# Optimization experiments

Hardware: AMD Instinct MI355X
Metric: run time of the kernel (lower is better)

## Reference

```python
"""Hybrid decoder residual block (1 layer), causal.

Sub-layer 1 (token mixing): parallel branches on the same normalised, adaLN-modulated input.
  branch A: multi-scale retention (RetNet), chunkwise-recurrent form.
  branch B: dilated sliding-window softmax attention (LongNet mixture of dilations) with rotary,
            head groups (128,1), (512,4), (2048,16), groups combined by softmax denominators.
  One combined input projection feeds all head groups of both mixers; each branch is projected
  to D_MODEL, merged with per-channel sigmoid gates (one per branch), then one output projection.
Sub-layer 2 (channel mixing): gated MLP with a causal depthwise conv (width 3) before the activation.
Every sub-layer: RMSNorm -> adaLN shift/scale -> sub-layer -> RMSNorm -> adaLN gate -> residual add.

Inputs: x (BATCH, SEQ, D_MODEL) f32, c (BATCH, D_MODEL) f32, positions (BATCH, SEQ) int32,
        learned parameters stacked with a leading DEPTH axis.
Output: (BATCH, SEQ, D_MODEL).
"""
import jax, jax.numpy as jnp
from jax import lax
import numpy as np

D_MODEL = 2048
BATCH = 4
SEQ = 8192
DEPTH = 1

RET_HEADS = 8
RET_QK_DIM = 256
RET_V_DIM = 512
RET_CHUNK = 128
ATT_GROUPS = ((128, 1), (512, 4), (2048, 16))
ATT_HEADS_PER_GROUP = 6
ATT_HEAD_DIM = 128
ATT_BLOCK = 128
ROPE_THETA = 10000.0
D_FF = 5632
CONV_WIDTH = 3
NORM_EPS = 1e-6

N_ATT_GROUPS = len(ATT_GROUPS)
RET_QK_W = RET_HEADS * RET_QK_DIM
RET_V_W = RET_HEADS * RET_V_DIM
ATT_HEADS = N_ATT_GROUPS * ATT_HEADS_PER_GROUP
ATT_W = ATT_HEADS * ATT_HEAD_DIM
IN_PROJ_SIZES = (RET_QK_W, RET_QK_W, RET_V_W, RET_V_W, ATT_W, ATT_W, ATT_W)
IN_PROJ_W = sum(IN_PROJ_SIZES)
N_BRANCHES = 2


def rms_norm(x, gain):
    xf = x.astype(jnp.float32)
    y = xf * lax.rsqrt(jnp.mean(xf * xf, axis=-1, keepdims=True) + NORM_EPS)
    return (y * gain.astype(jnp.float32)).astype(x.dtype)


def modulate(h, shift, scale):
    return h * (1.0 + scale[:, None, :]) + shift[:, None, :]


def rotary(t, positions):
    d = t.shape[-1]
    inv_freq = ROPE_THETA ** (-jnp.arange(0, d, 2, dtype=jnp.float32) / d)
    ang = positions.astype(jnp.float32)[:, :, None] * inv_freq
    cos = jnp.cos(ang)[:, :, None, :]
    sin = jnp.sin(ang)[:, :, None, :]
    tf = t.astype(jnp.float32)
    t1, t2 = tf[..., : d // 2], tf[..., d // 2:]
    out = jnp.concatenate([t1 * cos - t2 * sin, t2 * cos + t1 * sin], axis=-1)
    return out.astype(t.dtype)


def in_projection(h, w_in):
    proj = h @ w_in
    return jnp.split(proj, list(np.cumsum(IN_PROJ_SIZES)[:-1]), axis=-1)


def retention_chunkwise(q, k, v):
    """Multi-scale retention, chunkwise recurrent form.
    q, k: (B, S, H, dk) (already rotated), v: (B, S, H, dv) -> (B, S, H, dv) float32."""
    B, S, H, dk = q.shape
    dv = v.shape[-1]
    C = RET_CHUNK
    N = S // C
    qf = q.astype(jnp.float32)
    kf = k.astype(jnp.float32) * (dk ** -0.5)
    vf = v.astype(jnp.float32)
    log_gamma = jnp.log1p(-jnp.exp2(-5.0 - jnp.arange(H, dtype=jnp.float32)))
    idx = jnp.arange(C, dtype=jnp.float32)
    dist = idx[:, None] - idx[None, :]
    decay_mat = jnp.where(dist[None] >= 0,
                          jnp.exp(jnp.maximum(dist, 0.0)[None] * log_gamma[:, None, None]), 0.0)
    xi = jnp.exp((idx[None, :] + 1.0) * log_gamma[:, None])
    zeta = jnp.exp((C - 1.0 - idx[None, :]) * log_gamma[:, None])
    gamma_c = jnp.exp(C * log_gamma)

    def to_chunks(t):
        return t.reshape(B, N, C, H, t.shape[-1]).transpose(1, 0, 3, 2, 4)

    def step(state, inp):
        qc, kc, vc = inp
        scores = jnp.einsum('bhid,bhjd->bhij', qc, kc) * decay_mat
        inner = jnp.einsum('bhij,bhjv->bhiv', scores, vc)
        cross = jnp.einsum('bhid,bhdv->bhiv', qc, state) * xi[None, :, :, None]
        new_state = state * gamma_c[None, :, None, None] + jnp.einsum(
            'bhjd,bhjv->bhdv', kc, vc * zeta[None, :, :, None])
        return new_state, inner + cross

    state0 = jnp.zeros((B, H, dk, dv), jnp.float32)
    _, out = lax.scan(step, state0, (to_chunks(qf), to_chunks(kf), to_chunks(vf)))
    return out.transpose(1, 0, 3, 2, 4).reshape(B, S, H, dv)


def dilated_window_attention(q, k, v, window, dilation):
    """Causal dilated sliding-window attention for one head group.
    Query t attends to t, t-r, t-2r, ..., t-window (r = dilation). Keys are gathered by stride:
    the sequence is split into r stride classes, in which the pattern is a contiguous causal band
    of span window/r, swept in blocks of ATT_BLOCK queries against the current and previous block.
    q, k, v: (B, S, H, dh). Returns out (B, S, H, dh) and log softmax denominator (B, S, H)."""
    B, S, H, dh = q.shape
    span = window // dilation
    L = ATT_BLOCK
    assert span <= L
    n = S // dilation
    nb = -(-n // L)
    n_pad = nb * L

    def to_classes(t):
        t = t.reshape(B, n, dilation, H, dh).transpose(0, 2, 3, 1, 4)
        t = jnp.pad(t, ((0, 0), (0, 0), (0, 0), (0, n_pad - n), (0, 0)))
        return t.reshape(B, dilation, H, nb, L, dh)

    def with_prev_block(t):
        prev = jnp.pad(t[:, :, :, :-1], ((0, 0), (0, 0), (0, 0), (1, 0), (0, 0), (0, 0)))
        return jnp.concatenate([prev, t], axis=4)

    qb = to_classes(q)
    kw = with_prev_block(to_classes(k))
    vw = with_prev_block(to_classes(v))
    s = jnp.einsum('brhnqd,brhnkd->brhnqk', qb, kw).astype(jnp.float32) * (dh ** -0.5)
    iq = jnp.arange(L)[:, None]
    ik = jnp.arange(2 * L)[None, :]
    blk = jnp.arange(nb)[:, None, None]
    dist = L + iq - ik
    kpos = blk * L - L + ik
    valid = (dist >= 0) & (dist <= span) & (kpos >= 0)
    s = jnp.where(valid, s, -jnp.inf)
    m = jnp.max(s, axis=-1, keepdims=True)
    p = jnp.exp(s - m)
    denom = jnp.sum(p, axis=-1, keepdims=True)
    o = jnp.einsum('brhnqk,brhnkd->brhnqd', p, vw.astype(jnp.float32)) / denom
    lse = (m + jnp.log(denom))[..., 0]
    o = o.reshape(B, dilation, H, n_pad, dh)[:, :, :, :n].transpose(0, 3, 1, 2, 4).reshape(B, S, H, dh)
    lse = lse.reshape(B, dilation, H, n_pad)[..., :n].transpose(0, 3, 1, 2).reshape(B, S, H)
    return o.astype(q.dtype), lse


def hybrid_mixer(h, positions, w_in, ret_norm_gain, w_ret_out, w_att_out,
                 w_branch_gate, b_branch_gate, w_mix_out):
    B, S, _ = h.shape
    rq, rk, rv, rg, aq, ak, av = in_projection(h, w_in)

    rq = rotary(rq.reshape(B, S, RET_HEADS, RET_QK_DIM), positions)
    rk = rotary(rk.reshape(B, S, RET_HEADS, RET_QK_DIM), positions)
    rv = rv.reshape(B, S, RET_HEADS, RET_V_DIM)
    ret = retention_chunkwise(rq, rk, rv)
    ret = ret * lax.rsqrt(jnp.mean(ret * ret, axis=-1, keepdims=True) + NORM_EPS)
    ret = (ret * ret_norm_gain.astype(jnp.float32)).astype(h.dtype).reshape(B, S, RET_V_W)
    y_ret = (jax.nn.silu(rg) * ret) @ w_ret_out

    aq = rotary(aq.reshape(B, S, ATT_HEADS, ATT_HEAD_DIM), positions)
    ak = rotary(ak.reshape(B, S, ATT_HEADS, ATT_HEAD_DIM), positions)
    av = av.reshape(B, S, ATT_HEADS, ATT_HEAD_DIM)
    outs, lses = [], []
    for g, (window, dilation) in enumerate(ATT_GROUPS):
        sl = slice(g * ATT_HEADS_PER_GROUP, (g + 1) * ATT_HEADS_PER_GROUP)
        o, lse = dilated_window_attention(aq[:, :, sl], ak[:, :, sl], av[:, :, sl], window, dilation)
        outs.append(o)
        lses.append(lse)
    alpha = jax.nn.softmax(jnp.stack(lses, axis=0), axis=0)
    att = jnp.concatenate([outs[g] * alpha[g][..., None].astype(h.dtype) for g in range(N_ATT_GROUPS)],
                          axis=2).reshape(B, S, ATT_W)
    y_att = att @ w_att_out

    gates = jax.nn.sigmoid(h @ w_branch_gate + b_branch_gate)
    g_ret, g_att = jnp.split(gates, N_BRANCHES, axis=-1)
    return (g_ret * y_ret + g_att * y_att) @ w_mix_out


def conv_ffn(h, w_ffn_up, conv_w, conv_b, w_ffn_down):
    S = h.shape[1]
    up = h @ w_ffn_up
    a, b = jnp.split(up, 2, axis=-1)
    a_pad = jnp.pad(a, ((0, 0), (CONV_WIDTH - 1, 0), (0, 0)))
    a_conv = conv_b
    for j in range(CONV_WIDTH):
        start = CONV_WIDTH - 1 - j
        a_conv = a_conv + conv_w[j] * a_pad[:, start:start + S]
    return (jax.nn.gelu(a_conv, approximate=True) * b) @ w_ffn_down


def setup_inputs(seed: int = 0) -> dict:
    key = jax.random.key(seed)
    ks = jax.random.split(key, 20)
    f32 = jnp.float32

    def nrm(k, shape, fan_in, mult=1.0):
        return jax.random.normal(k, shape, f32) * (mult * fan_in ** -0.5)

    def gain(k, shape):
        return 1.0 + 0.05 * jax.random.normal(k, shape, f32)

    return {
        "x": jax.random.normal(ks[0], (BATCH, SEQ, D_MODEL), f32),
        "c": jax.random.normal(ks[1], (BATCH, D_MODEL), f32),
        "positions": jnp.broadcast_to(jnp.arange(SEQ, dtype=jnp.int32)[None, :], (BATCH, SEQ)),
        "w_ada": nrm(ks[2], (DEPTH, D_MODEL, 6 * D_MODEL), D_MODEL, 0.5),
        "b_ada": 0.01 * jax.random.normal(ks[3], (DEPTH, 6 * D_MODEL), f32),
        "g_pre_mix": gain(ks[4], (DEPTH, D_MODEL)),
        "w_in": nrm(ks[5], (DEPTH, D_MODEL, IN_PROJ_W), D_MODEL),
        "ret_norm_gain": gain(ks[6], (DEPTH, RET_HEADS, RET_V_DIM)),
        "w_ret_out": nrm(ks[7], (DEPTH, RET_V_W, D_MODEL), RET_V_W),
        "w_att_out": nrm(ks[8], (DEPTH, ATT_W, D_MODEL), ATT_W),
        "w_branch_gate": nrm(ks[9], (DEPTH, D_MODEL, N_BRANCHES * D_MODEL), D_MODEL),
        "b_branch_gate": 0.01 * jax.random.normal(ks[10], (DEPTH, N_BRANCHES * D_MODEL), f32),
        "w_mix_out": nrm(ks[11], (DEPTH, D_MODEL, D_MODEL), D_MODEL),
        "g_post_mix": gain(ks[12], (DEPTH, D_MODEL)),
        "g_pre_ffn": gain(ks[13], (DEPTH, D_MODEL)),
        "w_ffn_up": nrm(ks[14], (DEPTH, D_MODEL, 2 * D_FF), D_MODEL),
        "conv_w": nrm(ks[15], (DEPTH, CONV_WIDTH, D_FF), CONV_WIDTH),
        "conv_b": 0.01 * jax.random.normal(ks[16], (DEPTH, D_FF), f32),
        "w_ffn_down": nrm(ks[17], (DEPTH, D_FF, D_MODEL), D_FF),
        "g_post_ffn": gain(ks[18], (DEPTH, D_MODEL)),
    }


def reference(x, c, positions, w_ada, b_ada, g_pre_mix, w_in, ret_norm_gain, w_ret_out, w_att_out,
              w_branch_gate, b_branch_gate, w_mix_out, g_post_mix, g_pre_ffn, w_ffn_up, conv_w,
              conv_b, w_ffn_down, g_post_ffn):
    cond = jax.nn.silu(c)
    for l in range(DEPTH):
        ada = cond @ w_ada[l] + b_ada[l]
        sh_m, sc_m, gt_m, sh_f, sc_f, gt_f = jnp.split(ada, 6, axis=-1)
        h = modulate(rms_norm(x, g_pre_mix[l]), sh_m, sc_m)
        y = hybrid_mixer(h, positions, w_in[l], ret_norm_gain[l], w_ret_out[l], w_att_out[l],
                         w_branch_gate[l], b_branch_gate[l], w_mix_out[l])
        x = x + gt_m[:, None, :] * rms_norm(y, g_post_mix[l])
        h = modulate(rms_norm(x, g_pre_ffn[l]), sh_f, sc_f)
        y = conv_ffn(h, w_ffn_up[l], conv_w[l], conv_b[l], w_ffn_down[l])
        x = x + gt_f[:, None, :] * rms_norm(y, g_post_ffn[l])
    return x
```

## Files before the change

### kernel.hip

```cpp
#include <hip/hip_runtime.h>
#include <hip/hip_cooperative_groups.h>
#include <cstdio>
#include <cstdint>
namespace cg = cooperative_groups;

#define DI __device__ __forceinline__
#define LAS __attribute__((address_space(3)))
typedef unsigned short bf16_t;
typedef short bf16x8 __attribute__((ext_vector_type(8)));
typedef short s16x4 __attribute__((ext_vector_type(4)));
typedef float f32x4 __attribute__((ext_vector_type(4)));
typedef unsigned u32x4 __attribute__((ext_vector_type(4)));
typedef unsigned u32x2 __attribute__((ext_vector_type(2)));

#ifndef PHMASK
#define PHMASK 0xFFFF
#endif
#ifndef N_LAUNCH_PER_PHASE
#define N_LAUNCH_PER_PHASE 0
#endif

constexpr int T_TOK = 32768, DM = 2048, SEQ = 8192, NB = 4;
constexpr int FF = 5632;
constexpr int LDS_BYTES = 131072;
constexpr size_t MiB = 1u << 20;
constexpr size_t WS_ADA = 0;
constexpr size_t WS_LSE = 1 * MiB;
constexpr size_t WS_RETSS = 4 * MiB;
constexpr size_t WS_WUP = 12 * MiB;
constexpr size_t WS_WDOWN = 56 * MiB;
constexpr size_t WS_WIN = 78 * MiB;
constexpr size_t WS_WGATE = 153 * MiB;
constexpr size_t WS_WRET = 169 * MiB;
constexpr size_t WS_WATT = 185 * MiB;
constexpr size_t WS_WMIX = 194 * MiB;
constexpr size_t WS_H = 206 * MiB;
constexpr size_t WS_RQ = 334 * MiB;
constexpr size_t WS_RK = 462 * MiB;
constexpr size_t WS_AQ = 590 * MiB;
constexpr size_t WS_AK = 734 * MiB;
constexpr size_t WS_AV = 878 * MiB;
constexpr size_t WS_GATES = 334 * MiB;
constexpr size_t WS_U = 734 * MiB;
constexpr size_t WS_U2 = 206 * MiB;
constexpr size_t WS_Y = 334 * MiB;
constexpr size_t WS_H2 = 78 * MiB;
constexpr size_t WS_A = 206 * MiB;
constexpr size_t WS_ACT = 558 * MiB;
constexpr size_t WS_Y2 = 78 * MiB;
constexpr size_t WS_END = 1022 * MiB;

struct Params {
    const float *x, *c; const int* pos;
    const float *w_ada, *b_ada, *g_pre_mix, *w_in, *ret_gain, *w_ret_out, *w_att_out, *w_gate, *b_gate, *w_mix, *g_post_mix, *g_pre_ffn, *w_up, *conv_w, *conv_b, *w_down, *g_post_ffn;
    float* out; unsigned char* ws; int ph_lo, ph_hi;
};

typedef __bf16 bf16x2_t __attribute__((ext_vector_type(2)));
DI unsigned cvt_pk_bf16(float lo, float hi) { bf16x2_t v = {(__bf16)lo, (__bf16)hi}; return __builtin_bit_cast(unsigned, v); }
DI float bflo(unsigned w) { return __uint_as_float(w << 16); }
DI float bfhi(unsigned w) { return __uint_as_float(w & 0xffff0000u); }
DI float wave_sum(float v) {
#pragma unroll
    for (int o = 1; o < 64; o <<= 1) v += __shfl_xor(v, o);
    return v;
}
DI float sigmoidf_(float v) { return 1.0f / (1.0f + __expf(-v)); }
DI f32x4 mfma16(bf16x8 a, bf16x8 b, f32x4 c) { return __builtin_amdgcn_mfma_f32_16x16x32_bf16(a, b, c, 0, 0, 0); }
DI s16x4 tr_read(LAS unsigned char* p) { return __builtin_amdgcn_ds_read_tr16_b64_v4i16((LAS s16x4*)p); }
DI bf16x8 tr_read2(LAS unsigned char* p0, LAS unsigned char* p1) { s16x4 lo = tr_read(p0), hi = tr_read(p1); return __builtin_shufflevector(lo, hi, 0, 1, 2, 3, 4, 5, 6, 7); }

namespace pg8 {
constexpr int BM = 256, BK = 64, HALF = 128, HTB = HALF * BK * 2, STAGE_BYTES = 8 * HTB, NXCD = 8, WGM = 8;
DI int lds_byte(int r, int c) { const int st = (r >> 4) * 2 + (c >> 5), rr = r & 15, cc = c & 31, ob = rr * 64 + cc * 2; return st * 1024 + (ob ^ (((ob >> 9) & 1) << 5)); }
DI void stage_rc(int b, int& R, int& C) { const int st = b / 1024, sb = b % 1024, swz = sb ^ (((sb >> 9) & 1) << 5); R = (st >> 1) * 16 + swz / 64; C = (st & 1) * 32 + (swz % 64) / 2; }
struct Unit { int pm, pn; };
struct Gemm { const bf16_t* A; const bf16_t* Bt; int M, N, K; };
struct StaticOrder {
    int nM, nN, nwg, G, c, skip_lo, skip_n;
    DI void init(int M, int N, int G_, int c_, int slo = 1 << 30, int sn = 0) { nM = M / BM; nN = N / BM; nwg = nM * nN; G = G_; c = c_; skip_lo = slo; skip_n = sn; }
    DI bool next(int i, Unit& u) const {
        const long L = (long)i * G + c; if (L >= nwg) return false;
        int wgid = (int)L; { const int q = nwg / NXCD, r = nwg % NXCD, xcd = wgid % NXCD, off = wgid / NXCD; wgid = (xcd < r ? xcd * (q + 1) : r * (q + 1) + (xcd - r) * q) + off; }
        const int nig = WGM * nN, gid = wgid / nig, fm = gid * WGM, gsz = (nM - fm) < WGM ? (nM - fm) : WGM;
        u.pm = fm + ((wgid % nig) % gsz); u.pn = (wgid % nig) / gsz; if (u.pn >= skip_lo) u.pn += skip_n; return true;
    }
};

template <class Epi>
DI void gemm_phase(LAS unsigned char* lds, const Gemm g, const StaticOrder& S, const Epi& E) {
    const int tid = threadIdx.x, wid = __builtin_amdgcn_readfirstlane(tid >> 6), lane = tid & 63, wr = wid >> 2, wc = wid & 3, fr = lane & 15, fq = lane >> 4;
    const int K = g.K, nt = K / BK;
    unsigned voffA[2];
#pragma unroll
    for (int i = 0; i < 2; ++i) { int R, C; stage_rc(tid * 16 + i * 8192, R, C); voffA[i] = (unsigned)(R * K + C) * 2u; }
    const size_t kstep = (size_t)(BK * 2);
    const size_t hstep = (size_t)HALF * K * 2;
    const size_t tstep = 2 * hstep;
    const unsigned ldsw = (unsigned)wid * 1024u;
    const int aoff = lds_byte(wr * 64 + fr, fq * 8), boff = lds_byte(wc * 32 + fr, fq * 8);
#define PG8_SA(b, h) (((b) * 2 + (h)) * HTB)
#define PG8_SB(b, h) ((4 + (b) * 2 + (h)) * HTB)
#define PG8_STAGE(bufoff, gbase) do { _Pragma("unroll") for (int _i = 0; _i < 2; ++_i) \
        __builtin_amdgcn_global_load_lds((const unsigned*)((const char*)(gbase) + voffA[_i]), (LAS unsigned*)(lds + (bufoff) + ldsw + _i * 8192), 16, 0, 0); } while (0)
#define PG8_LDA(dst, b, h) do { _Pragma("unroll") for (int m = 0; m < 4; ++m) _Pragma("unroll") for (int k = 0; k < 2; ++k) dst[m][k] = *(const LAS bf16x8*)(lds + PG8_SA(b, h) + aoff + m * 2048 + k * 1024); } while (0)
#define PG8_LDB(dst, b, h) do { _Pragma("unroll") for (int n = 0; n < 2; ++n) _Pragma("unroll") for (int k = 0; k < 2; ++k) dst[n][k] = *(const LAS bf16x8*)(lds + PG8_SB(b, h) + boff + n * 2048 + k * 1024); } while (0)
#define PG8_MMA(ai, bj, At, Bt) do { __builtin_amdgcn_s_setprio(1); _Pragma("unroll") for (int m = 0; m < 4; ++m) _Pragma("unroll") for (int n = 0; n < 2; ++n) _Pragma("unroll") for (int k = 0; k < 2; ++k) \
        acc[ai][bj][m][n] = __builtin_amdgcn_mfma_f32_16x16x32_bf16(Bt[n][k], At[m][k], acc[ai][bj][m][n], 0, 0, 0); __builtin_amdgcn_s_setprio(0); } while (0)
#define PG8_WAIT_V(n) asm volatile("s_waitcnt vmcnt(" #n ")" ::: "memory")
#define PG8_WAIT_L(n) asm volatile("s_waitcnt lgkmcnt(" #n ")" ::: "memory")
#define PG8_BAR __builtin_amdgcn_s_barrier()
#define PG8_SCHED __builtin_amdgcn_sched_barrier(0)
    Unit cur, nxt; int ui = 0;
    if (!S.next(0, cur)) return;
    f32x4 acc[2][2][4][2];
#pragma unroll
    for (int a = 0; a < 2; ++a)
#pragma unroll
        for (int b = 0; b < 2; ++b)
#pragma unroll
            for (int m = 0; m < 4; ++m)
#pragma unroll
                for (int n = 0; n < 2; ++n) acc[a][b][m][n] = (f32x4){0.f, 0.f, 0.f, 0.f};
    bf16x8 At[4][2], B0[2][2], B1[2][2];
    const char* cA = (const char*)g.A + (size_t)cur.pm * tstep; const char* cB = (const char*)g.Bt + (size_t)cur.pn * tstep;
    PG8_STAGE(PG8_SB(0, 0), cB); PG8_STAGE(PG8_SA(0, 0), cA); PG8_STAGE(PG8_SB(0, 1), cB + hstep); PG8_STAGE(PG8_SA(0, 1), cA + hstep);
    if (wr == 1) PG8_BAR;
    PG8_WAIT_V(4); PG8_BAR;
    PG8_STAGE(PG8_SB(1, 0), cB + kstep); PG8_STAGE(PG8_SA(1, 0), cA + kstep); PG8_STAGE(PG8_SB(1, 1), cB + hstep + kstep);
    PG8_WAIT_V(6); PG8_BAR;
    for (;;) {
        const bool has_next = S.next(ui + 1, nxt);
        const char* nA = has_next ? (const char*)g.A + (size_t)nxt.pm * tstep : cA; const char* nB = has_next ? (const char*)g.Bt + (size_t)nxt.pn * tstep : cB;
        for (int t = 0; t < nt; t += 2) {
            const bool last = (t == nt - 2);
            const char* a1 = cA + (size_t)(t + 1) * kstep;
            const char* a2 = last ? nA : cA + (size_t)(t + 2) * kstep; const char* b2 = last ? nB : cB + (size_t)(t + 2) * kstep;
            const char* a3 = a2 + kstep; const char* b3 = b2 + kstep;
            PG8_LDB(B0, 0, 0); PG8_SCHED; PG8_LDA(At, 0, 0); PG8_STAGE(PG8_SA(1, 1), a1 + hstep);
            PG8_WAIT_L(8); PG8_BAR; PG8_WAIT_L(0); PG8_MMA(0, 0, At, B0); PG8_BAR; PG8_SCHED;
            PG8_LDB(B1, 0, 1); PG8_STAGE(PG8_SB(0, 0), b2);
            PG8_BAR; PG8_WAIT_L(0); PG8_MMA(0, 1, At, B1); PG8_BAR;
            PG8_LDA(At, 0, 1); PG8_STAGE(PG8_SA(0, 0), a2);
            PG8_BAR; PG8_WAIT_L(0); PG8_MMA(1, 0, At, B0); PG8_BAR; PG8_SCHED;
            PG8_STAGE(PG8_SB(0, 1), b2 + hstep);
            PG8_WAIT_V(6); PG8_BAR; PG8_MMA(1, 1, At, B1); PG8_BAR;
            PG8_LDB(B0, 1, 0); PG8_SCHED; PG8_LDA(At, 1, 0); PG8_STAGE(PG8_SA(0, 1), a2 + hstep);
            PG8_WAIT_L(8); PG8_BAR; PG8_WAIT_L(0); PG8_MMA(0, 0, At, B0); PG8_BAR; PG8_SCHED;
            PG8_LDB(B1, 1, 1); PG8_STAGE(PG8_SB(1, 0), b3);
            PG8_BAR; PG8_WAIT_L(0); PG8_MMA(0, 1, At, B1); PG8_BAR;
            PG8_LDA(At, 1, 1); PG8_STAGE(PG8_SA(1, 0), a3);
            PG8_BAR; PG8_WAIT_L(0); PG8_MMA(1, 0, At, B0); PG8_BAR; PG8_SCHED;
            PG8_STAGE(PG8_SB(1, 1), b3 + hstep);
            PG8_WAIT_V(6); PG8_BAR; PG8_MMA(1, 1, At, B1); PG8_BAR;
        }
        E(acc, cur, wr, wc, fr, fq);
        if (!has_next) break;
#pragma unroll
        for (int a = 0; a < 2; ++a)
#pragma unroll
            for (int b = 0; b < 2; ++b)
#pragma unroll
                for (int m = 0; m < 4; ++m)
#pragma unroll
                    for (int n = 0; n < 2; ++n) acc[a][b][m][n] = (f32x4){0.f, 0.f, 0.f, 0.f};
        cur = nxt; cA = nA; cB = nB; ++ui;
    }
    PG8_WAIT_V(0);
    if (wr == 0) PG8_BAR;
    PG8_BAR;
#undef PG8_SA
#undef PG8_SB
#undef PG8_STAGE
#undef PG8_LDA
#undef PG8_LDB
#undef PG8_MMA
#undef PG8_WAIT_V
#undef PG8_WAIT_L
#undef PG8_BAR
#undef PG8_SCHED
}
}
using pg8::Unit;
typedef f32x4 AccT[2][2][4][2];

DI u32x4 pack8(const f32x4& v0, const f32x4& v1) { u32x4 w; w.x = cvt_pk_bf16(v0[0], v0[1]); w.y = cvt_pk_bf16(v0[2], v0[3]); w.z = cvt_pk_bf16(v1[0], v1[1]); w.w = cvt_pk_bf16(v1[2], v1[3]); return w; }

struct EpiStoreBf16 {
    bf16_t* O; int ld;
    DI void operator()(const AccT& acc, const Unit& u, int wr, int wc, int fr, int fq) const {
        const int row0 = u.pm * 256 + wr * 64 + fr, col0 = u.pn * 256 + wc * 32 + 8 * fq;
#pragma unroll
        for (int ai = 0; ai < 2; ++ai)
#pragma unroll
            for (int m = 0; m < 4; ++m) { bf16_t* rowp = O + (size_t)(row0 + ai * 128 + m * 16) * ld + col0;
#pragma unroll
                for (int bj = 0; bj < 2; ++bj) *(u32x4*)(rowp + bj * 128) = pack8(acc[ai][bj][m][0], acc[ai][bj][m][1]); }
    }
};

template <int HD>
DI void rope_store(const AccT& acc, int rowbase, const int* pos, bf16_t* dst, int ld, int c1, int half, int ibase, float scale) {
    float invf[2][4];
#pragma unroll
    for (int n = 0; n < 2; ++n)
#pragma unroll
        for (int j = 0; j < 4; ++j) invf[n][j] = exp2f(-(float)(ibase + 4 * n + j) * (2.0f / HD) * 13.287712379549449f);
#pragma unroll
    for (int ai = 0; ai < 2; ++ai)
#pragma unroll
        for (int m = 0; m < 4; ++m) {
            const int row = rowbase + ai * 128 + m * 16; const float ps = (float)pos[row];
            f32x4 o1[2], o2[2];
#pragma unroll
            for (int n = 0; n < 2; ++n)
#pragma unroll
                for (int j = 0; j < 4; ++j) {
                    const float ang = ps * invf[n][j]; const float rev = __builtin_amdgcn_fractf(ang * 0.15915494309189535f);
                    const float sn = __builtin_amdgcn_sinf(rev), cs = __builtin_amdgcn_cosf(rev);
                    const float t1 = acc[ai][0][m][n][j], t2 = acc[ai][1][m][n][j];
                    o1[n][j] = (t1 * cs - t2 * sn) * scale; o2[n][j] = (t2 * cs + t1 * sn) * scale;
                }
            bf16_t* rowp = dst + (size_t)row * ld + c1;
            *(u32x4*)rowp = pack8(o1[0], o1[1]); *(u32x4*)(rowp + half) = pack8(o2[0], o2[1]);
        }
}

struct EpiInProj {
    bf16_t *rq, *rk, *rv, *aq, *ak, *av; const int* pos;
    DI void operator()(const AccT& acc, const Unit& u, int wr, int wc, int fr, int fq) const {
        const int pn = u.pn, rowbase = u.pm * 256 + wr * 64 + fr;
        if (pn < 16) {
            bf16_t* dst = pn < 8 ? rq : rk; const float scale = pn < 8 ? 1.0f : 0.0625f;
            rope_store<256>(acc, rowbase, pos, dst, 2048, 256 * (pn & 7) + 32 * wc + 8 * fq, 128, 32 * wc + 8 * fq, scale);
        } else if (pn < 32) {
            const int col0 = (pn - 16) * 256 + wc * 32 + 8 * fq;
#pragma unroll
            for (int ai = 0; ai < 2; ++ai)
#pragma unroll
                for (int m = 0; m < 4; ++m) { bf16_t* rowp = rv + (size_t)(rowbase + ai * 128 + m * 16) * 4096 + col0;
#pragma unroll
                    for (int bj = 0; bj < 2; ++bj) *(u32x4*)(rowp + bj * 128) = pack8(acc[ai][bj][m][0], acc[ai][bj][m][1]); }
        } else if (pn < 66) {
            const int q9 = pn - 48; bf16_t* dst = q9 < 9 ? aq : ak; const int t9 = q9 < 9 ? q9 : q9 - 9;
            const int head = 2 * t9 + (wc >> 1), ib = 32 * (wc & 1) + 8 * fq;
            rope_store<128>(acc, rowbase, pos, dst, 2304, head * 128 + ib, 64, ib, 1.0f);
        } else {
            const int col0 = (pn - 66) * 256 + wc * 32 + 8 * fq;
#pragma unroll
            for (int ai = 0; ai < 2; ++ai)
#pragma unroll
                for (int m = 0; m < 4; ++m) { bf16_t* rowp = av + (size_t)(rowbase + ai * 128 + m * 16) * 2304 + col0;
#pragma unroll
                    for (int bj = 0; bj < 2; ++bj) *(u32x4*)(rowp + bj * 128) = pack8(acc[ai][bj][m][0], acc[ai][bj][m][1]); }
        }
    }
};

struct EpiRetGate {
    bf16_t* ret; const float* retss; const float* gain;
    DI void operator()(const AccT& acc, const Unit& u, int wr, int wc, int fr, int fq) const {
        const int rowbase = u.pm * 256 + wr * 64 + fr, head = u.pn >> 1;
#pragma unroll
        for (int ai = 0; ai < 2; ++ai)
#pragma unroll
            for (int m = 0; m < 4; ++m) {
                const int row = rowbase + ai * 128 + m * 16;
                const f32x4 s0 = *(const f32x4*)(retss + ((size_t)row * 8 + head) * 8), s1 = *(const f32x4*)(retss + ((size_t)row * 8 + head) * 8 + 4);
                const float ss = ((s0[0] + s0[1]) + (s0[2] + s0[3])) + ((s1[0] + s1[1]) + (s1[2] + s1[3]));
                const float rs = 1.0f / sqrtf(ss * (1.0f / 512.0f) + 1e-6f);
#pragma unroll
                for (int bj = 0; bj < 2; ++bj) {
                    const int col = u.pn * 256 + bj * 128 + wc * 32 + 8 * fq;
                    bf16_t* pr = ret + (size_t)row * 4096 + col;
                    const u32x4 rr = *(const u32x4*)pr; const f32x4 g0 = *(const f32x4*)(gain + col), g1 = *(const f32x4*)(gain + col + 4);
                    const float rf[8] = {bflo(rr.x), bfhi(rr.x), bflo(rr.y), bfhi(rr.y), bflo(rr.z), bfhi(rr.z), bflo(rr.w), bfhi(rr.w)};
                    f32x4 o0, o1;
#pragma unroll
                    for (int j = 0; j < 4; ++j) {
                        const float a0 = acc[ai][bj][m][0][j], a1 = acc[ai][bj][m][1][j];
                        o0[j] = a0 * sigmoidf_(a0) * (rf[j] * rs * g0[j]); o1[j] = a1 * sigmoidf_(a1) * (rf[4 + j] * rs * g1[j]);
                    }
                    *(u32x4*)pr = pack8(o0, o1);
                }
            }
    }
};

struct EpiGates {
    bf16_t* O; const float* bias;
    DI void operator()(const AccT& acc, const Unit& u, int wr, int wc, int fr, int fq) const {
        const int rowbase = u.pm * 256 + wr * 64 + fr;
#pragma unroll
        for (int bj = 0; bj < 2; ++bj) {
            const int col = u.pn * 256 + bj * 128 + wc * 32 + 8 * fq;
            const f32x4 b0 = *(const f32x4*)(bias + col), b1 = *(const f32x4*)(bias + col + 4);
#pragma unroll
            for (int ai = 0; ai < 2; ++ai)
#pragma unroll
                for (int m = 0; m < 4; ++m) {
                    f32x4 o0, o1;
#pragma unroll
                    for (int j = 0; j < 4; ++j) { o0[j] = sigmoidf_(acc[ai][bj][m][0][j] + b0[j]); o1[j] = sigmoidf_(acc[ai][bj][m][1][j] + b1[j]); }
                    *(u32x4*)(O + (size_t)(rowbase + ai * 128 + m * 16) * 4096 + col) = pack8(o0, o1);
                }
        }
    }
};

struct EpiYRet {
    float* U; const bf16_t* gates;
    DI void operator()(const AccT& acc, const Unit& u, int wr, int wc, int fr, int fq) const {
        const int rowbase = u.pm * 256 + wr * 64 + fr;
#pragma unroll
        for (int ai = 0; ai < 2; ++ai)
#pragma unroll
            for (int m = 0; m < 4; ++m) {
                const int row = rowbase + ai * 128 + m * 16;
#pragma unroll
                for (int bj = 0; bj < 2; ++bj) {
                    const int col = u.pn * 256 + bj * 128 + wc * 32 + 8 * fq;
                    const u32x4 gg = *(const u32x4*)(gates + (size_t)row * 4096 + col);
                    f32x4 o0 = acc[ai][bj][m][0], o1 = acc[ai][bj][m][1];
                    o0[0] *= bflo(gg.x); o0[1] *= bfhi(gg.x); o0[2] *= bflo(gg.y); o0[3] *= bfhi(gg.y);
                    o1[0] *= bflo(gg.z); o1[1] *= bfhi(gg.z); o1[2] *= bflo(gg.w); o1[3] *= bfhi(gg.w);
                    float* pu = U + (size_t)row * 2048 + col; *(f32x4*)pu = o0; *(f32x4*)(pu + 4) = o1;
                }
            }
    }
};

struct EpiYAtt {
    const float* U; const bf16_t* gates; bf16_t* U2;
    DI void operator()(const AccT& acc, const Unit& u, int wr, int wc, int fr, int fq) const {
        const int rowbase = u.pm * 256 + wr * 64 + fr;
#pragma unroll
        for (int ai = 0; ai < 2; ++ai)
#pragma unroll
            for (int m = 0; m < 4; ++m) {
                const int row = rowbase + ai * 128 + m * 16;
#pragma unroll
                for (int bj = 0; bj < 2; ++bj) {
                    const int col = u.pn * 256 + bj * 128 + wc * 32 + 8 * fq;
                    const u32x4 gg = *(const u32x4*)(gates + (size_t)row * 4096 + 2048 + col);
                    const float* pu = U + (size_t)row * 2048 + col; const f32x4 u0 = *(const f32x4*)pu, u1 = *(const f32x4*)(pu + 4);
                    f32x4 o0 = acc[ai][bj][m][0], o1 = acc[ai][bj][m][1];
                    o0[0] = u0[0] + o0[0] * bflo(gg.x); o0[1] = u0[1] + o0[1] * bfhi(gg.x); o0[2] = u0[2] + o0[2] * bflo(gg.y); o0[3] = u0[3] + o0[3] * bfhi(gg.y);
                    o1[0] = u1[0] + o1[0] * bflo(gg.z); o1[1] = u1[1] + o1[1] * bfhi(gg.z); o1[2] = u1[2] + o1[2] * bflo(gg.w); o1[3] = u1[3] + o1[3] * bfhi(gg.w);
                    *(u32x4*)(U2 + (size_t)row * 2048 + col) = pack8(o0, o1);
                }
            }
    }
};

DI float gelu_tanh(float v) {
    const float uu = 0.7978845608028654f * (v + 0.044715f * v * v * v);
    const float e = __expf(2.0f * uu);
    const float th = 1.0f - 2.0f / (e + 1.0f);
    return 0.5f * v * (1.0f + th);
}
struct EpiConvAct {
    const bf16_t* A; bf16_t* ACT; const float* conv_w; const float* conv_b;
    DI void operator()(const AccT& acc, const Unit& u, int wr, int wc, int fr, int fq) const {
        const int rowbase = u.pm * 256 + wr * 64 + fr;
#pragma unroll
        for (int bj = 0; bj < 2; ++bj) {
            const int col = u.pn * 256 + bj * 128 + wc * 32 + 8 * fq;
            float w0[8], w1[8], w2[8], cb[8];
#pragma unroll
            for (int e = 0; e < 8; ++e) { w0[e] = conv_w[col + e]; w1[e] = conv_w[FF + col + e]; w2[e] = conv_w[2 * FF + col + e]; cb[e] = conv_b[col + e]; }
#pragma unroll
            for (int ai = 0; ai < 2; ++ai)
#pragma unroll
                for (int m = 0; m < 4; ++m) {
                    const int row = rowbase + ai * 128 + m * 16; const int s = row & (SEQ - 1);
                    const bf16_t* pa = A + (size_t)row * FF + col;
                    const u32x4 z = {0u, 0u, 0u, 0u};
                    const u32x4 a0 = *(const u32x4*)pa;
                    const u32x4 a1 = s >= 1 ? *(const u32x4*)(pa - FF) : z;
                    const u32x4 a2 = s >= 2 ? *(const u32x4*)(pa - 2 * FF) : z;
                    const float f0[8] = {bflo(a0.x), bfhi(a0.x), bflo(a0.y), bfhi(a0.y), bflo(a0.z), bfhi(a0.z), bflo(a0.w), bfhi(a0.w)};
                    const float f1[8] = {bflo(a1.x), bfhi(a1.x), bflo(a1.y), bfhi(a1.y), bflo(a1.z), bfhi(a1.z), bflo(a1.w), bfhi(a1.w)};
                    const float f2[8] = {bflo(a2.x), bfhi(a2.x), bflo(a2.y), bfhi(a2.y), bflo(a2.z), bfhi(a2.z), bflo(a2.w), bfhi(a2.w)};
                    f32x4 o0, o1;
#pragma unroll
                    for (int j = 0; j < 4; ++j) {
                        const float c0 = cb[j] + w0[j] * f0[j] + w1[j] * f1[j] + w2[j] * f2[j];
                        const float c1 = cb[4 + j] + w0[4 + j] * f0[4 + j] + w1[4 + j] * f1[4 + j] + w2[4 + j] * f2[4 + j];
                        o0[j] = gelu_tanh(c0) * acc[ai][bj][m][0][j]; o1[j] = gelu_tanh(c1) * acc[ai][bj][m][1][j];
                    }
                    *(u32x4*)(ACT + (size_t)row * FF + col) = pack8(o0, o1);
                }
        }
    }
};

DI int invperm32(int c) { return 16 * ((c >> 2) & 1) + 4 * (c >> 3) + (c & 3); }
DI int slot_std(int c) { return (c & ~31) | invperm32(c & 31); }
DI int slot_win(int c) {
    if (c >= 12288 && c < 16896) { const int tc = c & 255, hh = tc >> 7, bj = (tc >> 6) & 1, i64 = tc & 63, x = 64 * hh + i64; return (c & ~255) + 128 * bj + (x & ~31) + invperm32(x & 31); }
    return slot_std(c);
}
DI void transpose_item(const float* W, int K, int N, bf16_t* WT, int mode, LAS float* scr, int item, int lane) {
    const int nblk = N / 32, kb = item / nblk, nb = item % nblk, k0 = 64 * kb, n0 = 32 * nb;
#pragma unroll 8
    for (int i = 0; i < 32; ++i) { const int kk = 2 * i + (lane >> 5); scr[kk * 33 + (lane & 31)] = W[(size_t)(k0 + kk) * N + n0 + (lane & 31)]; }
    asm volatile("s_waitcnt lgkmcnt(0)" ::: "memory");
    const int c = lane & 7;
#pragma unroll
    for (int j = 0; j < 4; ++j) { const int n = (lane >> 3) + 8 * j; const LAS float* s = scr + (8 * c) * 33 + n;
        u32x4 o; o.x = cvt_pk_bf16(s[0 * 33], s[1 * 33]); o.y = cvt_pk_bf16(s[2 * 33], s[3 * 33]); o.z = cvt_pk_bf16(s[4 * 33], s[5 * 33]); o.w = cvt_pk_bf16(s[6 * 33], s[7 * 33]);
        const int drow = mode ? slot_win(n0 + n) : slot_std(n0 + n);
        *(u32x4*)(WT + (size_t)drow * K + k0 + 8 * c) = o; }
    asm volatile("s_waitcnt lgkmcnt(0)" ::: "memory");
}

DI void phase0(const Params& p, LAS unsigned char* lds) {
    const int tid = threadIdx.x, lane = tid & 63, wave = tid >> 6;
    LAS float* sc = (LAS float*)lds;
    LAS float* red = sc + 8192;
    float* ada = (float*)(p.ws + WS_ADA);
    for (int i = tid; i < 8192; i += 512) { const float v = p.c[i]; sc[i] = v / (1.0f + __expf(-v)); }
    __syncthreads();
    for (int cb = blockIdx.x; cb < 256; cb += gridDim.x) {
        if (lane < 48) {
            float a0 = 0.f, a1 = 0.f, a2 = 0.f, a3 = 0.f;
            const float* wp = p.w_ada + (size_t)(256 * wave) * 12288 + 48 * cb + lane;
#pragma unroll 8
            for (int k = 0; k < 256; ++k) { const float wv = wp[(size_t)k * 12288]; const int kk = 256 * wave + k;
                a0 += sc[kk] * wv; a1 += sc[2048 + kk] * wv; a2 += sc[4096 + kk] * wv; a3 += sc[6144 + kk] * wv; }
            red[(wave * 4 + 0) * 48 + lane] = a0; red[(wave * 4 + 1) * 48 + lane] = a1; red[(wave * 4 + 2) * 48 + lane] = a2; red[(wave * 4 + 3) * 48 + lane] = a3;
        }
        __syncthreads();
        if (tid < 192) { const int b = tid / 48, l = tid % 48; float s = 0.f;
#pragma unroll
            for (int w = 0; w < 8; ++w) s += red[(w * 4 + b) * 48 + l];
            ada[b * 12288 + 48 * cb + l] = s + p.b_ada[48 * cb + l]; }
        __syncthreads();
    }
    LAS float* scr = (LAS float*)(lds + 40960 + wave * 8448);
    const int gw = blockIdx.x * 8 + wave, NGW = gridDim.x * 8;
    constexpr int I_IN = (2048 / 64) * (19200 / 32), I_GATE = (2048 / 64) * (4096 / 32), I_RET = (4096 / 64) * (2048 / 32), I_ATT = (2304 / 64) * (2048 / 32),
                  I_MIX = (2048 / 64) * (2048 / 32), I_UP = (2048 / 64) * (11264 / 32), I_DOWN = (5632 / 64) * (2048 / 32);
    constexpr int NITEMS = I_IN + I_GATE + I_RET + I_ATT + I_MIX + I_UP + I_DOWN;
    for (int it = gw; it < NITEMS; it += NGW) {
        int r = it;
        if (r < I_IN) { transpose_item(p.w_in, 2048, 19200, (bf16_t*)(p.ws + WS_WIN), 1, scr, r, lane); continue; } r -= I_IN;
        if (r < I_GATE) { transpose_item(p.w_gate, 2048, 4096, (bf16_t*)(p.ws + WS_WGATE), 0, scr, r, lane); continue; } r -= I_GATE;
        if (r < I_RET) { transpose_item(p.w_ret_out, 4096, 2048, (bf16_t*)(p.ws + WS_WRET), 0, scr, r, lane); continue; } r -= I_RET;
        if (r < I_ATT) { transpose_item(p.w_att_out, 2304, 2048, (bf16_t*)(p.ws + WS_WATT), 0, scr, r, lane); continue; } r -= I_ATT;
        if (r < I_MIX) { transpose_item(p.w_mix, 2048, 2048, (bf16_t*)(p.ws + WS_WMIX), 0, scr, r, lane); continue; } r -= I_MIX;
        if (r < I_UP) { transpose_item(p.w_up, 2048, 11264, (bf16_t*)(p.ws + WS_WUP), 0, scr, r, lane); continue; } r -= I_UP;
        transpose_item(p.w_down, 5632, 2048, (bf16_t*)(p.ws + WS_WDOWN), 0, scr, r, lane);
    }
}

DI void phase_h(const Params& p) {
    const int lane = threadIdx.x & 63, wave = threadIdx.x >> 6;
    const float* ada = (const float*)(p.ws + WS_ADA); bf16_t* H = (bf16_t*)(p.ws + WS_H);
    for (int row = blockIdx.x * 8 + wave; row < T_TOK; row += gridDim.x * 8) {
        const float* xr = p.x + (size_t)row * DM; const int b = row / SEQ;
        f32x4 v[4][2]; float ss = 0.f;
#pragma unroll
        for (int it = 0; it < 4; ++it) { const int col = (it * 64 + lane) * 8; v[it][0] = *(const f32x4*)(xr + col); v[it][1] = *(const f32x4*)(xr + col + 4);
#pragma unroll
            for (int j = 0; j < 4; ++j) ss += v[it][0][j] * v[it][0][j] + v[it][1][j] * v[it][1][j]; }
        const float r = 1.0f / sqrtf(wave_sum(ss) * (1.0f / DM) + 1e-6f);
#pragma unroll
        for (int it = 0; it < 4; ++it) { const int col = (it * 64 + lane) * 8;
            f32x4 o[2];
#pragma unroll
            for (int hh = 0; hh < 2; ++hh) { const f32x4 g = *(const f32x4*)(p.g_pre_mix + col + 4 * hh), sh = *(const f32x4*)(ada + b * 12288 + col + 4 * hh), scl = *(const f32x4*)(ada + b * 12288 + 2048 + col + 4 * hh);
#pragma unroll
                for (int j = 0; j < 4; ++j) o[hh][j] = v[it][hh][j] * r * g[j] * (1.0f + scl[j]) + sh[j]; }
            *(u32x4*)(H + (size_t)row * DM + col) = pack8(o[0], o[1]); }
    }
}

DI void phase_postmix(const Params& p) {
    const int lane = threadIdx.x & 63, wave = threadIdx.x >> 6;
    const float* ada = (const float*)(p.ws + WS_ADA); const bf16_t* Y = (const bf16_t*)(p.ws + WS_Y); bf16_t* H2 = (bf16_t*)(p.ws + WS_H2);
    for (int row = blockIdx.x * 8 + wave; row < T_TOK; row += gridDim.x * 8) {
        const int b = row / SEQ; const float* ab = ada + b * 12288;
        f32x4 y[4][2]; float ss = 0.f;
#pragma unroll
        for (int it = 0; it < 4; ++it) { const int col = (it * 64 + lane) * 8; const u32x4 w = *(const u32x4*)(Y + (size_t)row * DM + col);
            y[it][0] = (f32x4){bflo(w.x), bfhi(w.x), bflo(w.y), bfhi(w.y)}; y[it][1] = (f32x4){bflo(w.z), bfhi(w.z), bflo(w.w), bfhi(w.w)};
#pragma unroll
            for (int j = 0; j < 4; ++j) ss += y[it][0][j] * y[it][0][j] + y[it][1][j] * y[it][1][j]; }
        const float ry = 1.0f / sqrtf(wave_sum(ss) * (1.0f / DM) + 1e-6f);
        float s1 = 0.f;
#pragma unroll
        for (int it = 0; it < 4; ++it) { const int col = (it * 64 + lane) * 8;
#pragma unroll
            for (int hh = 0; hh < 2; ++hh) { const f32x4 xv = *(const f32x4*)(p.x + (size_t)row * DM + col + 4 * hh), g = *(const f32x4*)(p.g_post_mix + col + 4 * hh), gt = *(const f32x4*)(ab + 4096 + col + 4 * hh);
                f32x4 o;
#pragma unroll
                for (int j = 0; j < 4; ++j) { o[j] = xv[j] + gt[j] * (y[it][hh][j] * ry * g[j]); s1 += o[j] * o[j]; }
                y[it][hh] = o; *(f32x4*)(p.out + (size_t)row * DM + col + 4 * hh) = o; } }
        const float r1 = 1.0f / sqrtf(wave_sum(s1) * (1.0f / DM) + 1e-6f);
#pragma unroll
        for (int it = 0; it < 4; ++it) { const int col = (it * 64 + lane) * 8; f32x4 o[2];
#pragma unroll
            for (int hh = 0; hh < 2; ++hh) { const f32x4 g = *(const f32x4*)(p.g_pre_ffn + col + 4 * hh), sh = *(const f32x4*)(ab + 6144 + col + 4 * hh), scl = *(const f32x4*)(ab + 8192 + col + 4 * hh);
#pragma unroll
                for (int j = 0; j < 4; ++j) o[hh][j] = y[it][hh][j] * r1 * g[j] * (1.0f + scl[j]) + sh[j]; }
            *(u32x4*)(H2 + (size_t)row * DM + col) = pack8(o[0], o[1]); }
    }
}

DI void phase_final(const Params& p) {
    const int lane = threadIdx.x & 63, wave = threadIdx.x >> 6;
    const float* ada = (const float*)(p.ws + WS_ADA); const bf16_t* Y = (const bf16_t*)(p.ws + WS_Y2);
    for (int row = blockIdx.x * 8 + wave; row < T_TOK; row += gridDim.x * 8) {
        const int b = row / SEQ; const float* ab = ada + b * 12288;
        f32x4 y[4][2]; float ss = 0.f;
#pragma unroll
        for (int it = 0; it < 4; ++it) { const int col = (it * 64 + lane) * 8; const u32x4 w = *(const u32x4*)(Y + (size_t)row * DM + col);
            y[it][0] = (f32x4){bflo(w.x), bfhi(w.x), bflo(w.y), bfhi(w.y)}; y[it][1] = (f32x4){bflo(w.z), bfhi(w.z), bflo(w.w), bfhi(w.w)};
#pragma unroll
            for (int j = 0; j < 4; ++j) ss += y[it][0][j] * y[it][0][j] + y[it][1][j] * y[it][1][j]; }
        const float ry = 1.0f / sqrtf(wave_sum(ss) * (1.0f / DM) + 1e-6f);
#pragma unroll
        for (int it = 0; it < 4; ++it) { const int col = (it * 64 + lane) * 8;
#pragma unroll
            for (int hh = 0; hh < 2; ++hh) { float* po = p.out + (size_t)row * DM + col + 4 * hh; const f32x4 xv = *(const f32x4*)po, g = *(const f32x4*)(p.g_post_ffn + col + 4 * hh), gt = *(const f32x4*)(ab + 10240 + col + 4 * hh);
                f32x4 o;
#pragma unroll
                for (int j = 0; j < 4; ++j) o[j] = xv[j] + gt[j] * (y[it][hh][j] * ry * g[j]);
                *(f32x4*)po = o; } }
    }
}

DI void phase_alpha(const Params& p) {
    bf16_t* att = (bf16_t*)(p.ws + WS_AQ); const float* lse = (const float*)(p.ws + WS_LSE);
    const size_t total = (size_t)T_TOK * 288, stride = (size_t)gridDim.x * 512;
    for (size_t idx = (size_t)blockIdx.x * 512 + threadIdx.x; idx < total; idx += stride) {
        const int t = (int)(idx / 288), ch = (int)(idx % 288), head = ch >> 4, g = head / 6, j = head - 6 * g;
        const float l0 = lse[(size_t)t * 18 + j], l1 = lse[(size_t)t * 18 + 6 + j], l2 = lse[(size_t)t * 18 + 12 + j];
        const float mm = fmaxf(l0, fmaxf(l1, l2)); const float e0 = __expf(l0 - mm), e1 = __expf(l1 - mm), e2 = __expf(l2 - mm);
        const float al = (g == 0 ? e0 : (g == 1 ? e1 : e2)) / (e0 + e1 + e2);
        u32x4* pa = (u32x4*)(att + (size_t)t * 2304 + ch * 8); const u32x4 w = *pa; u32x4 o;
        o.x = cvt_pk_bf16(bflo(w.x) * al, bfhi(w.x) * al); o.y = cvt_pk_bf16(bflo(w.y) * al, bfhi(w.y) * al);
        o.z = cvt_pk_bf16(bflo(w.z) * al, bfhi(w.z) * al); o.w = cvt_pk_bf16(bflo(w.w) * al, bfhi(w.w) * al);
        *pa = o;
    }
}

DI void phase_retention(const Params& p, LAS unsigned char* lds) {
    const int tid = threadIdx.x, lane = tid & 63, w = tid >> 6, fr = lane & 15, fq = lane >> 4;
    LAS unsigned char* Qs = lds; LAS unsigned char* Ks = lds + 33792; LAS unsigned char* Vs = lds + 67584; LAS unsigned char* St = lds + 76800; LAS unsigned char* Ps = lds + 110592;
    LAS float* red = (LAS float*)(lds + 119808);
    const bf16_t* rq = (const bf16_t*)(p.ws + WS_RQ); const bf16_t* rk = (const bf16_t*)(p.ws + WS_RK); bf16_t* rv = (bf16_t*)p.out; float* retss = (float*)(p.ws + WS_RETSS);
    for (int item = blockIdx.x; item < 256; item += gridDim.x) {
        const int q5 = item >> 3, bh = (item & 7) * 4 + (q5 & 3), slice = q5 >> 2, b = bh >> 3, h = bh & 7;
        const float lg = log1pf(-exp2f(-5.0f - (float)h));
        const float gamma_c = expf(64.0f * lg);
        float xq[4], xk[4];
#pragma unroll
        for (int i = 0; i < 4; ++i) { const int row = (tid + 512 * i) >> 5; xq[i] = expf(lg * (float)(row + 1)); xk[i] = expf(-lg * (float)(row + 1)); }
        const size_t tok0 = (size_t)b * SEQ;
        const bf16_t* qbase = rq + tok0 * 2048 + h * 256 + (tid & 31) * 8; const bf16_t* kbase = rk + tok0 * 2048 + h * 256 + (tid & 31) * 8;
        bf16_t* vbase = rv + tok0 * 4096 + h * 512 + slice * 64;
        u32x4 pq[4], pk[4], pv;
        f32x4 Sreg[2][4];
#pragma unroll
        for (int a = 0; a < 2; ++a)
#pragma unroll
            for (int bb = 0; bb < 4; ++bb) Sreg[a][bb] = (f32x4){0.f, 0.f, 0.f, 0.f};
        for (int i = tid; i < 33792 / 16; i += 512) ((LAS u32x4*)St)[i] = (u32x4){0u, 0u, 0u, 0u};
#define RET_LOAD(c) do { _Pragma("unroll") for (int i = 0; i < 4; ++i) { const int row = (tid + 512 * i) >> 5; \
            pq[i] = *(const u32x4*)(qbase + (size_t)(64 * (c) + row) * 2048); pk[i] = *(const u32x4*)(kbase + (size_t)(64 * (c) + row) * 2048); } \
            pv = *(const u32x4*)(vbase + (size_t)(64 * (c) + (tid >> 3)) * 4096 + (tid & 7) * 8); } while (0)
#define RET_STORE() do { _Pragma("unroll") for (int i = 0; i < 4; ++i) { const int e = tid + 512 * i, row = e >> 5, pc = e & 31; \
            u32x4 o; o.x = cvt_pk_bf16(bflo(pq[i].x) * xq[i], bfhi(pq[i].x) * xq[i]); o.y = cvt_pk_bf16(bflo(pq[i].y) * xq[i], bfhi(pq[i].y) * xq[i]); \
            o.z = cvt_pk_bf16(bflo(pq[i].z) * xq[i], bfhi(pq[i].z) * xq[i]); o.w = cvt_pk_bf16(bflo(pq[i].w) * xq[i], bfhi(pq[i].w) * xq[i]); \
            *(LAS u32x4*)(Qs + row * 528 + pc * 16) = o; \
            o.x = cvt_pk_bf16(bflo(pk[i].x) * xk[i], bfhi(pk[i].x) * xk[i]); o.y = cvt_pk_bf16(bflo(pk[i].y) * xk[i], bfhi(pk[i].y) * xk[i]); \
            o.z = cvt_pk_bf16(bflo(pk[i].z) * xk[i], bfhi(pk[i].z) * xk[i]); o.w = cvt_pk_bf16(bflo(pk[i].w) * xk[i], bfhi(pk[i].w) * xk[i]); \
            *(LAS u32x4*)(Ks + row * 528 + pc * 16) = o; } \
            *(LAS u32x4*)(Vs + (tid >> 3) * 144 + (tid & 7) * 16) = pv; } while (0)
        RET_LOAD(0); RET_STORE();
        __syncthreads();
        for (int c = 0; c < 128; ++c) {
            if (c + 1 < 128) RET_LOAD(c + 1);
            {
                const int jt = w >> 1, it0 = (w & 1) * 2;
                f32x4 sa[2] = {(f32x4){0.f, 0.f, 0.f, 0.f}, (f32x4){0.f, 0.f, 0.f, 0.f}};
#pragma unroll
                for (int ks = 0; ks < 8; ++ks) {
                    const bf16x8 kf = *(const LAS bf16x8*)(Ks + (16 * jt + fr) * 528 + (32 * ks + 8 * fq) * 2);
#pragma unroll
                    for (int t = 0; t < 2; ++t) { const bf16x8 qf = *(const LAS bf16x8*)(Qs + (16 * (it0 + t) + fr) * 528 + (32 * ks + 8 * fq) * 2); sa[t] = mfma16(kf, qf, sa[t]); }
                }
#pragma unroll
                for (int t = 0; t < 2; ++t) { const int iq = 16 * (it0 + t) + fr, jk0 = 16 * jt + 4 * fq;
                    u32x2 o; o.x = cvt_pk_bf16(jk0 + 0 <= iq ? sa[t][0] : 0.f, jk0 + 1 <= iq ? sa[t][1] : 0.f); o.y = cvt_pk_bf16(jk0 + 2 <= iq ? sa[t][2] : 0.f, jk0 + 3 <= iq ? sa[t][3] : 0.f);
                    *(LAS u32x2*)(Ps + iq * 144 + jk0 * 2) = o; }
            }
            {
#pragma unroll
                for (int ks = 0; ks < 2; ++ks) {
                    const int j0 = 32 * ks + 8 * fq + (fr >> 2);
                    bf16x8 kt[2], vf[4];
#pragma unroll
                    for (int dd = 0; dd < 2; ++dd) { LAS unsigned char* a0 = Ks + j0 * 528 + (16 * (2 * w + dd) + 4 * (fr & 3)) * 2; kt[dd] = tr_read2(a0, a0 + 4 * 528); }
#pragma unroll
                    for (int vt = 0; vt < 4; ++vt) { LAS unsigned char* a0 = Vs + j0 * 144 + (16 * vt + 4 * (fr & 3)) * 2; vf[vt] = tr_read2(a0, a0 + 4 * 144); }
#pragma unroll
                    for (int dd = 0; dd < 2; ++dd)
#pragma unroll
                        for (int vt = 0; vt < 4; ++vt) Sreg[dd][vt] = mfma16(kt[dd], vf[vt], Sreg[dd][vt]);
                }
#pragma unroll
                for (int dd = 0; dd < 2; ++dd)
#pragma unroll
                    for (int vt = 0; vt < 4; ++vt) Sreg[dd][vt] *= gamma_c;
            }
            __syncthreads();
            {
                const int vt = w >> 1, it0 = (w & 1) * 2;
                f32x4 oa[2] = {(f32x4){0.f, 0.f, 0.f, 0.f}, (f32x4){0.f, 0.f, 0.f, 0.f}};
#pragma unroll
                for (int ks = 0; ks < 8; ++ks) {
                    const bf16x8 sf = *(const LAS bf16x8*)(St + (16 * vt + fr) * 528 + (32 * ks + 8 * fq) * 2);
#pragma unroll
                    for (int t = 0; t < 2; ++t) { const bf16x8 qf = *(const LAS bf16x8*)(Qs + (16 * (it0 + t) + fr) * 528 + (32 * ks + 8 * fq) * 2); oa[t] = mfma16(sf, qf, oa[t]); }
                }
#pragma unroll
                for (int ks = 0; ks < 2; ++ks) {
                    const int j0 = 32 * ks + 8 * fq + (fr >> 2);
                    LAS unsigned char* a0 = Vs + j0 * 144 + (16 * vt + 4 * (fr & 3)) * 2; const bf16x8 vf = tr_read2(a0, a0 + 4 * 144);
#pragma unroll
                    for (int t = 0; t < 2; ++t) { const bf16x8 pf = *(const LAS bf16x8*)(Ps + (16 * (it0 + t) + fr) * 144 + (32 * ks + 8 * fq) * 2); oa[t] = mfma16(vf, pf, oa[t]); }
                }
#pragma unroll
                for (int t = 0; t < 2; ++t) { const int iq = 16 * (it0 + t) + fr;
                    u32x2 o; o.x = cvt_pk_bf16(oa[t][0], oa[t][1]); o.y = cvt_pk_bf16(oa[t][2], oa[t][3]);
                    *(u32x2*)(vbase + (size_t)(64 * c + iq) * 4096 + 16 * vt + 4 * fq) = o;
                    float ss = (oa[t][0] * oa[t][0] + oa[t][1] * oa[t][1]) + (oa[t][2] * oa[t][2] + oa[t][3] * oa[t][3]);
                    ss += __shfl_xor(ss, 16); ss += __shfl_xor(ss, 32);
                    if (fq == 0) red[iq * 4 + vt] = ss; }
            }
            __syncthreads();
#pragma unroll
            for (int dd = 0; dd < 2; ++dd)
#pragma unroll
                for (int vt = 0; vt < 4; ++vt) { u32x2 o; o.x = cvt_pk_bf16(Sreg[dd][vt][0], Sreg[dd][vt][1]); o.y = cvt_pk_bf16(Sreg[dd][vt][2], Sreg[dd][vt][3]);
                    *(LAS u32x2*)(St + (16 * vt + fr) * 528 + (16 * (2 * w + dd) + 4 * fq) * 2) = o; }
            if (c + 1 < 128) RET_STORE();
            if (tid < 64) retss[((tok0 + 64 * c + tid) * 8 + h) * 8 + slice] = (red[tid * 4 + 0] + red[tid * 4 + 1]) + (red[tid * 4 + 2] + red[tid * 4 + 3]);
            __syncthreads();
        }
#undef RET_LOAD
#undef RET_STORE
    }
}

DI void phase_attention(const Params& p, LAS unsigned char* lds) {
    const int tid = threadIdx.x, lane = tid & 63, w = tid >> 6, fr = lane & 15, fq = lane >> 4;
    LAS unsigned char* Ks = lds; LAS unsigned char* Vs = lds + 52224; LAS unsigned char* Ps = lds + 104448;
    LAS float* mx = (LAS float*)(lds + 130048); LAS float* sm = mx + 128;
    bf16_t* aq = (bf16_t*)(p.ws + WS_AQ); const bf16_t* ak = (const bf16_t*)(p.ws + WS_AK); const bf16_t* av = (const bf16_t*)(p.ws + WS_AV); float* lse = (float*)(p.ws + WS_LSE);
    for (int item = blockIdx.x; item < 9216; item += gridDim.x) {
        const int hf = item & 1; int rest = item >> 1; const int cbk = rest & 63; rest >>= 6; const int head = rest % 18, b = rest / 18;
        const int g = head / 6, rsh = 2 * g, r = 1 << rsh, cls = cbk & (r - 1), nb = cbk >> rsh;
        const int pq0 = nb * 128 + 64 * hf, pk0 = pq0 - 128;
        const size_t tokb = (size_t)b * SEQ;
#pragma unroll
        for (int i = 0; i < 6; ++i) { const int e = tid + 512 * i, row = e >> 4, pc = e & 15; const int pk = pk0 + row; const bool valid = pk >= 0;
            const size_t off = (tokb + (size_t)(valid ? pk : 0) * r + cls) * 2304 + head * 128 + pc * 8;
            u32x4 kv = *(const u32x4*)(ak + off), vv = *(const u32x4*)(av + off);
            if (!valid) { kv = (u32x4){0u, 0u, 0u, 0u}; vv = kv; }
            *(LAS u32x4*)(Ks + row * 272 + pc * 16) = kv; *(LAS u32x4*)(Vs + row * 272 + pc * 16) = vv; }
        const int qt = w & 3, kh = w >> 2, qq = 16 * qt + fr;
        bf16x8 qf[4];
        { const bf16_t* qp = aq + (tokb + (size_t)(pq0 + qq) * r + cls) * 2304 + head * 128 + 8 * fq;
#pragma unroll
          for (int ks = 0; ks < 4; ++ks) qf[ks] = *(const bf16x8*)(qp + 32 * ks); }
        __syncthreads();
        f32x4 sa[6];
#pragma unroll
        for (int kt = 0; kt < 6; ++kt) { sa[kt] = (f32x4){0.f, 0.f, 0.f, 0.f};
#pragma unroll
            for (int ks = 0; ks < 4; ++ks) { const bf16x8 kf = *(const LAS bf16x8*)(Ks + (96 * kh + 16 * kt + fr) * 272 + (32 * ks + 8 * fq) * 2); sa[kt] = mfma16(kf, qf[ks], sa[kt]); } }
        const float sc2 = 0.08838834764831845f * 1.4426950408889634f;
        float mloc = -INFINITY;
#pragma unroll
        for (int kt = 0; kt < 6; ++kt)
#pragma unroll
            for (int j = 0; j < 4; ++j) { const int kk = 96 * kh + 16 * kt + 4 * fq + j; const bool valid = (kk >= qq) && (kk <= qq + 128) && (pk0 + kk >= 0);
                const float s = valid ? sa[kt][j] * sc2 : -INFINITY; sa[kt][j] = s; mloc = fmaxf(mloc, s); }
        mloc = fmaxf(mloc, __shfl_xor(mloc, 16)); mloc = fmaxf(mloc, __shfl_xor(mloc, 32));
        if (fq == 0) mx[kh * 64 + qq] = mloc;
        __syncthreads();
        const float mrow = fmaxf(mx[qq], mx[64 + qq]);
        float lsum = 0.f;
#pragma unroll
        for (int kt = 0; kt < 6; ++kt) { f32x4 pv;
#pragma unroll
            for (int j = 0; j < 4; ++j) { pv[j] = __builtin_amdgcn_exp2f(sa[kt][j] - mrow); lsum += pv[j]; }
            u32x2 o; o.x = cvt_pk_bf16(pv[0], pv[1]); o.y = cvt_pk_bf16(pv[2], pv[3]);
            *(LAS u32x2*)(Ps + qq * 400 + (96 * kh + 16 * kt + 4 * fq) * 2) = o; }
        lsum += __shfl_xor(lsum, 16); lsum += __shfl_xor(lsum, 32);
        if (fq == 0) sm[kh * 64 + qq] = lsum;
        __syncthreads();
        f32x4 oa[4];
#pragma unroll
        for (int t = 0; t < 4; ++t) oa[t] = (f32x4){0.f, 0.f, 0.f, 0.f};
#pragma unroll
        for (int ks = 0; ks < 6; ++ks) {
            const int j0 = 32 * ks + 8 * fq + (fr >> 2);
            LAS unsigned char* a0 = Vs + j0 * 272 + (16 * w + 4 * (fr & 3)) * 2; const bf16x8 vf = tr_read2(a0, a0 + 4 * 272);
#pragma unroll
            for (int t = 0; t < 4; ++t) { const bf16x8 pf = *(const LAS bf16x8*)(Ps + (16 * t + fr) * 400 + (32 * ks + 8 * fq) * 2); oa[t] = mfma16(vf, pf, oa[t]); }
        }
#pragma unroll
        for (int t = 0; t < 4; ++t) { const int q2 = 16 * t + fr; const float l = sm[q2] + sm[64 + q2], inv = 1.0f / l;
            const size_t tok = tokb + (size_t)(pq0 + q2) * r + cls;
            u32x2 o; o.x = cvt_pk_bf16(oa[t][0] * inv, oa[t][1] * inv); o.y = cvt_pk_bf16(oa[t][2] * inv, oa[t][3] * inv);
            *(u32x2*)(aq + tok * 2304 + head * 128 + 16 * w + 4 * fq) = o;
            if (w == 0 && fq == 0) lse[tok * 18 + head] = fmaxf(mx[q2], mx[64 + q2]) * 0.6931471805599453f + logf(l); }
        __syncthreads();
    }
}

constexpr int N_PHASES = 13;
__global__ void __launch_bounds__(512, 2) mega(Params p) {
    extern __shared__ __attribute__((aligned(16))) unsigned char shm[];
    LAS unsigned char* lds = (LAS unsigned char*)shm;
    unsigned char* ws = p.ws;
    const int G = gridDim.x, c = blockIdx.x;
    if (p.ph_lo <= 0 && 0 < p.ph_hi) {
        if (0 > p.ph_lo) cg::this_grid().sync();

#if (PHMASK >> 0) & 1
            phase0(p, lds);
#endif
    }
    if (p.ph_lo <= 1 && 1 < p.ph_hi) {
        if (1 > p.ph_lo) cg::this_grid().sync();

#if (PHMASK >> 1) & 1
            phase_h(p);
#endif
    }
    if (p.ph_lo <= 2 && 2 < p.ph_hi) {
        if (2 > p.ph_lo) cg::this_grid().sync();

#if (PHMASK >> 2) & 1
            pg8::Gemm g{(const bf16_t*)(ws + WS_H), (const bf16_t*)(ws + WS_WIN), T_TOK, 59 * 256, 2048}; pg8::StaticOrder S; S.init(T_TOK, 59 * 256, G, c, 32, 16);
            EpiInProj E{(bf16_t*)(ws + WS_RQ), (bf16_t*)(ws + WS_RK), (bf16_t*)p.out, (bf16_t*)(ws + WS_AQ), (bf16_t*)(ws + WS_AK), (bf16_t*)(ws + WS_AV), p.pos};
            pg8::gemm_phase(lds, g, S, E);
#endif
    }
    if (p.ph_lo <= 3 && 3 < p.ph_hi) {
        if (3 > p.ph_lo) cg::this_grid().sync();

#if (PHMASK >> 3) & 1
            phase_retention(p, lds); __syncthreads();
#endif
#if (PHMASK >> 13) & 1
            phase_attention(p, lds);
#endif
    }
    if (p.ph_lo <= 4 && 4 < p.ph_hi) {
        if (4 > p.ph_lo) cg::this_grid().sync();

#if (PHMASK >> 4) & 1
            { pg8::Gemm g{(const bf16_t*)(ws + WS_H), (const bf16_t*)(ws + WS_WIN) + (size_t)8192 * 2048, T_TOK, 4096, 2048}; pg8::StaticOrder S; S.init(T_TOK, 4096, G, c);
              EpiRetGate E{(bf16_t*)p.out, (const float*)(ws + WS_RETSS), p.ret_gain}; pg8::gemm_phase(lds, g, S, E); }
#endif
#if (PHMASK >> 14) & 1
            { pg8::Gemm g{(const bf16_t*)(ws + WS_H), (const bf16_t*)(ws + WS_WGATE), T_TOK, 4096, 2048}; pg8::StaticOrder S; S.init(T_TOK, 4096, G, c);
              EpiGates E{(bf16_t*)(ws + WS_GATES), p.b_gate}; pg8::gemm_phase(lds, g, S, E); }
#endif
#if (PHMASK >> 15) & 1
            phase_alpha(p);
#endif
    }
    if (p.ph_lo <= 5 && 5 < p.ph_hi) {
        if (5 > p.ph_lo) cg::this_grid().sync();

#if (PHMASK >> 5) & 1
            pg8::Gemm g{(const bf16_t*)p.out, (const bf16_t*)(ws + WS_WRET), T_TOK, 2048, 4096}; pg8::StaticOrder S; S.init(T_TOK, 2048, G, c);
            EpiYRet E{(float*)(ws + WS_U), (const bf16_t*)(ws + WS_GATES)}; pg8::gemm_phase(lds, g, S, E);
#endif
    }
    if (p.ph_lo <= 6 && 6 < p.ph_hi) {
        if (6 > p.ph_lo) cg::this_grid().sync();

#if (PHMASK >> 6) & 1
            pg8::Gemm g{(const bf16_t*)(ws + WS_AQ), (const bf16_t*)(ws + WS_WATT), T_TOK, 2048, 2304}; pg8::StaticOrder S; S.init(T_TOK, 2048, G, c);
            EpiYAtt E{(const float*)(ws + WS_U), (const bf16_t*)(ws + WS_GATES), (bf16_t*)(ws + WS_U2)}; pg8::gemm_phase(lds, g, S, E);
#endif
    }
    if (p.ph_lo <= 7 && 7 < p.ph_hi) {
        if (7 > p.ph_lo) cg::this_grid().sync();

#if (PHMASK >> 7) & 1
            pg8::Gemm g{(const bf16_t*)(ws + WS_U2), (const bf16_t*)(ws + WS_WMIX), T_TOK, 2048, 2048}; pg8::StaticOrder S; S.init(T_TOK, 2048, G, c);
            EpiStoreBf16 E{(bf16_t*)(ws + WS_Y), 2048}; pg8::gemm_phase(lds, g, S, E);
#endif
    }
    if (p.ph_lo <= 8 && 8 < p.ph_hi) {
        if (8 > p.ph_lo) cg::this_grid().sync();

#if (PHMASK >> 8) & 1
            phase_postmix(p);
#endif
    }
    if (p.ph_lo <= 9 && 9 < p.ph_hi) {
        if (9 > p.ph_lo) cg::this_grid().sync();

#if (PHMASK >> 9) & 1
            pg8::Gemm g{(const bf16_t*)(ws + WS_H2), (const bf16_t*)(ws + WS_WUP), T_TOK, FF, 2048}; pg8::StaticOrder S; S.init(T_TOK, FF, G, c);
            EpiStoreBf16 E{(bf16_t*)(ws + WS_A), FF}; pg8::gemm_phase(lds, g, S, E);
#endif
    }
    if (p.ph_lo <= 10 && 10 < p.ph_hi) {
        if (10 > p.ph_lo) cg::this_grid().sync();

#if (PHMASK >> 10) & 1
            pg8::Gemm g{(const bf16_t*)(ws + WS_H2), (const bf16_t*)(ws + WS_WUP) + (size_t)FF * 2048, T_TOK, FF, 2048}; pg8::StaticOrder S; S.init(T_TOK, FF, G, c);
            EpiConvAct E{(const bf16_t*)(ws + WS_A), (bf16_t*)(ws + WS_ACT), p.conv_w, p.conv_b}; pg8::gemm_phase(lds, g, S, E);
#endif
    }
    if (p.ph_lo <= 11 && 11 < p.ph_hi) {
        if (11 > p.ph_lo) cg::this_grid().sync();

#if (PHMASK >> 11) & 1
            pg8::Gemm g{(const bf16_t*)(ws + WS_ACT), (const bf16_t*)(ws + WS_WDOWN), T_TOK, 2048, FF}; pg8::StaticOrder S; S.init(T_TOK, 2048, G, c);
            EpiStoreBf16 E{(bf16_t*)(ws + WS_Y2), 2048}; pg8::gemm_phase(lds, g, S, E);
#endif
    }
    if (p.ph_lo <= 12 && 12 < p.ph_hi) {
        if (12 > p.ph_lo) cg::this_grid().sync();

#if (PHMASK >> 12) & 1
            phase_final(p);
#endif
    }
}

extern "C" void kernel_launch(void* const* d_in, const int* in_sizes, int n_in, void* d_out, int out_size, void* d_ws, size_t ws_size, hipStream_t stream) {
    static int grid = 0;
    if (grid == 0) {
        if (n_in != 20 || ws_size < WS_END) { fprintf(stderr, "kernel_launch: unexpected n_in %d or ws_size %zu (need %zu)\n", n_in, ws_size, (size_t)WS_END); grid = -1; return; }
        int dev = 0, cus = 0, per_cu = 0;
        hipGetDevice(&dev); hipDeviceGetAttribute(&cus, hipDeviceAttributeMultiprocessorCount, dev);
        if (hipFuncSetAttribute((const void*)mega, hipFuncAttributeMaxDynamicSharedMemorySize, LDS_BYTES) != hipSuccess) { fprintf(stderr, "kernel_launch: hipFuncSetAttribute failed\n"); grid = -1; return; }
        if (hipOccupancyMaxActiveBlocksPerMultiprocessor(&per_cu, (const void*)mega, 512, LDS_BYTES) != hipSuccess || per_cu < 1) { fprintf(stderr, "kernel_launch: occupancy query says %d\n", per_cu); per_cu = 1; }
        (void)hipGetLastError();
        grid = cus * 1;
    }
    if (grid < 0) return;
    Params p{};
    p.x = (const float*)d_in[0]; p.c = (const float*)d_in[1]; p.pos = (const int*)d_in[2]; p.w_ada = (const float*)d_in[3]; p.b_ada = (const float*)d_in[4]; p.g_pre_mix = (const float*)d_in[5];
    p.w_in = (const float*)d_in[6]; p.ret_gain = (const float*)d_in[7]; p.w_ret_out = (const float*)d_in[8]; p.w_att_out = (const float*)d_in[9]; p.w_gate = (const float*)d_in[10]; p.b_gate = (const float*)d_in[11];
    p.w_mix = (const float*)d_in[12]; p.g_post_mix = (const float*)d_in[13]; p.g_pre_ffn = (const float*)d_in[14]; p.w_up = (const float*)d_in[15]; p.conv_w = (const float*)d_in[16]; p.conv_b = (const float*)d_in[17];
    p.w_down = (const float*)d_in[18]; p.g_post_ffn = (const float*)d_in[19];
    p.out = (float*)d_out; p.ws = (unsigned char*)d_ws;
#if N_LAUNCH_PER_PHASE
    for (int ph = 0; ph < N_PHASES; ++ph) { p.ph_lo = ph; p.ph_hi = ph + 1; hipLaunchKernelGGL(mega, dim3(grid), dim3(512), LDS_BYTES, stream, p); }
#else
    p.ph_lo = 0; p.ph_hi = N_PHASES;
    void* args[] = {&p};
    hipError_t e = hipLaunchCooperativeKernel((const void*)mega, dim3(grid), dim3(512), args, LDS_BYTES, stream);
    if (e != hipSuccess) fprintf(stderr, "cooperative launch failed: %s (grid %d)\n", hipGetErrorString(e), grid);
#endif
}
```

Measured before the change: 8.071 ms.

## Fuse retention and attention output GEMMs, custom grid barrier, fast-math epilogues

Merges the retention-output and attention-output GEMMs into one two-segment GEMM. The accumulator is scaled by the ratio of the two gates between segments, so the f32 U intermediate and one grid sync go away. Also replaces cooperative-groups grid sync with a hand-written atomic barrier (workspace memset before launch), and switches sigmoid, gelu and rsqrt to hardware exp2/rcp/rsq builtins. It rewrites the alpha phase as one wave per token using shuffles, and restructures retention decay factor computation. The gate-ratio trick divides by the attention gate, which adds a precision risk, and the custom barrier relies on correct memory ordering.

```diff
diff --git a/kernel.hip b/kernel.hip
--- a/kernel.hip
+++ b/kernel.hip
@@ -65,7 +65,7 @@
     for (int o = 1; o < 64; o <<= 1) v += __shfl_xor(v, o);
     return v;
 }
-DI float sigmoidf_(float v) { return 1.0f / (1.0f + __expf(-v)); }
+DI float sigmoidf_(float v) { return __builtin_amdgcn_rcpf(1.0f + __builtin_amdgcn_exp2f(-1.4426950408889634f * v)); }
 DI f32x4 mfma16(bf16x8 a, bf16x8 b, f32x4 c) { return __builtin_amdgcn_mfma_f32_16x16x32_bf16(a, b, c, 0, 0, 0); }
 DI s16x4 tr_read(LAS unsigned char* p) { return __builtin_amdgcn_ds_read_tr16_b64_v4i16((LAS s16x4*)p); }
 DI bf16x8 tr_read2(LAS unsigned char* p0, LAS unsigned char* p1) { s16x4 lo = tr_read(p0), hi = tr_read(p1); return __builtin_shufflevector(lo, hi, 0, 1, 2, 3, 4, 5, 6, 7); }
@@ -75,7 +75,7 @@
 DI int lds_byte(int r, int c) { const int st = (r >> 4) * 2 + (c >> 5), rr = r & 15, cc = c & 31, ob = rr * 64 + cc * 2; return st * 1024 + (ob ^ (((ob >> 9) & 1) << 5)); }
 DI void stage_rc(int b, int& R, int& C) { const int st = b / 1024, sb = b % 1024, swz = sb ^ (((sb >> 9) & 1) << 5); R = (st >> 1) * 16 + swz / 64; C = (st & 1) * 32 + (swz % 64) / 2; }
 struct Unit { int pm, pn; };
-struct Gemm { const bf16_t* A; const bf16_t* Bt; int M, N, K; };
+struct Gemm { const bf16_t* A; const bf16_t* Bt; int M, N, K; const bf16_t* A1; const bf16_t* Bt1; int K1; };
 struct StaticOrder {
     int nM, nN, nwg, G, c, skip_lo, skip_n;
     DI void init(int M, int N, int G_, int c_, int slo = 1 << 30, int sn = 0) { nM = M / BM; nN = N / BM; nwg = nM * nN; G = G_; c = c_; skip_lo = slo; skip_n = sn; }
@@ -87,22 +87,19 @@
     }
 };
 
-template <class Epi>
+template <int NSEG, class Epi>
 DI void gemm_phase(LAS unsigned char* lds, const Gemm g, const StaticOrder& S, const Epi& E) {
     const int tid = threadIdx.x, wid = __builtin_amdgcn_readfirstlane(tid >> 6), lane = tid & 63, wr = wid >> 2, wc = wid & 3, fr = lane & 15, fq = lane >> 4;
-    const int K = g.K, nt = K / BK;
-    unsigned voffA[2];
-#pragma unroll
-    for (int i = 0; i < 2; ++i) { int R, C; stage_rc(tid * 16 + i * 8192, R, C); voffA[i] = (unsigned)(R * K + C) * 2u; }
+    int Rr[2], Cc[2];
+#pragma unroll
+    for (int i = 0; i < 2; ++i) stage_rc(tid * 16 + i * 8192, Rr[i], Cc[i]);
     const size_t kstep = (size_t)(BK * 2);
-    const size_t hstep = (size_t)HALF * K * 2;
-    const size_t tstep = 2 * hstep;
     const unsigned ldsw = (unsigned)wid * 1024u;
     const int aoff = lds_byte(wr * 64 + fr, fq * 8), boff = lds_byte(wc * 32 + fr, fq * 8);
 #define PG8_SA(b, h) (((b) * 2 + (h)) * HTB)
 #define PG8_SB(b, h) ((4 + (b) * 2 + (h)) * HTB)
-#define PG8_STAGE(bufoff, gbase) do { _Pragma("unroll") for (int _i = 0; _i < 2; ++_i) \
-        __builtin_amdgcn_global_load_lds((const unsigned*)((const char*)(gbase) + voffA[_i]), (LAS unsigned*)(lds + (bufoff) + ldsw + _i * 8192), 16, 0, 0); } while (0)
+#define PG8_STAGE(bufoff, gbase, VO) do { _Pragma("unroll") for (int _i = 0; _i < 2; ++_i) \
+        __builtin_amdgcn_global_load_lds((const unsigned*)((const char*)(gbase) + VO[_i]), (LAS unsigned*)(lds + (bufoff) + ldsw + _i * 8192), 16, 0, 0); } while (0)
 #define PG8_LDA(dst, b, h) do { _Pragma("unroll") for (int m = 0; m < 4; ++m) _Pragma("unroll") for (int k = 0; k < 2; ++k) dst[m][k] = *(const LAS bf16x8*)(lds + PG8_SA(b, h) + aoff + m * 2048 + k * 1024); } while (0)
 #define PG8_LDB(dst, b, h) do { _Pragma("unroll") for (int n = 0; n < 2; ++n) _Pragma("unroll") for (int k = 0; k < 2; ++k) dst[n][k] = *(const LAS bf16x8*)(lds + PG8_SB(b, h) + boff + n * 2048 + k * 1024); } while (0)
 #define PG8_MMA(ai, bj, At, Bt) do { __builtin_amdgcn_s_setprio(1); _Pragma("unroll") for (int m = 0; m < 4; ++m) _Pragma("unroll") for (int n = 0; n < 2; ++n) _Pragma("unroll") for (int k = 0; k < 2; ++k) \
@@ -111,7 +108,7 @@
 #define PG8_WAIT_L(n) asm volatile("s_waitcnt lgkmcnt(" #n ")" ::: "memory")
 #define PG8_BAR __builtin_amdgcn_s_barrier()
 #define PG8_SCHED __builtin_amdgcn_sched_barrier(0)
-    Unit cur, nxt; int ui = 0;
+    Unit cur, nxt; int ti = 0, seg = 0;
     if (!S.next(0, cur)) return;
     f32x4 acc[2][2][4][2];
 #pragma unroll
@@ -123,48 +120,69 @@
 #pragma unroll
                 for (int n = 0; n < 2; ++n) acc[a][b][m][n] = (f32x4){0.f, 0.f, 0.f, 0.f};
     bf16x8 At[4][2], B0[2][2], B1[2][2];
-    const char* cA = (const char*)g.A + (size_t)cur.pm * tstep; const char* cB = (const char*)g.Bt + (size_t)cur.pn * tstep;
-    PG8_STAGE(PG8_SB(0, 0), cB); PG8_STAGE(PG8_SA(0, 0), cA); PG8_STAGE(PG8_SB(0, 1), cB + hstep); PG8_STAGE(PG8_SA(0, 1), cA + hstep);
+    int Kc = g.K;
+    unsigned voffC[2];
+#pragma unroll
+    for (int i = 0; i < 2; ++i) voffC[i] = (unsigned)(Rr[i] * Kc + Cc[i]) * 2u;
+    size_t hstepC = (size_t)HALF * Kc * 2;
+    const char* cA = (const char*)g.A + (size_t)cur.pm * 2 * hstepC; const char* cB = (const char*)g.Bt + (size_t)cur.pn * 2 * hstepC;
+    PG8_STAGE(PG8_SB(0, 0), cB, voffC); PG8_STAGE(PG8_SA(0, 0), cA, voffC); PG8_STAGE(PG8_SB(0, 1), cB + hstepC, voffC); PG8_STAGE(PG8_SA(0, 1), cA + hstepC, voffC);
     if (wr == 1) PG8_BAR;
     PG8_WAIT_V(4); PG8_BAR;
-    PG8_STAGE(PG8_SB(1, 0), cB + kstep); PG8_STAGE(PG8_SA(1, 0), cA + kstep); PG8_STAGE(PG8_SB(1, 1), cB + hstep + kstep);
+    PG8_STAGE(PG8_SB(1, 0), cB + kstep, voffC); PG8_STAGE(PG8_SA(1, 0), cA + kstep, voffC); PG8_STAGE(PG8_SB(1, 1), cB + hstepC + kstep, voffC);
     PG8_WAIT_V(6); PG8_BAR;
     for (;;) {
-        const bool has_next = S.next(ui + 1, nxt);
-        const char* nA = has_next ? (const char*)g.A + (size_t)nxt.pm * tstep : cA; const char* nB = has_next ? (const char*)g.Bt + (size_t)nxt.pn * tstep : cB;
+        bool has_next; int nseg = 0;
+        if (NSEG > 1 && seg + 1 < NSEG) { has_next = true; nxt = cur; nseg = seg + 1; }
+        else has_next = S.next(ti + 1, nxt);
+        int Kn = Kc; const char* nA = cA; const char* nB = cB;
+        if (has_next) { Kn = (NSEG > 1 && nseg == 1) ? g.K1 : g.K;
+            nA = (const char*)((NSEG > 1 && nseg == 1) ? g.A1 : g.A) + (size_t)nxt.pm * 256 * Kn * 2; nB = (const char*)((NSEG > 1 && nseg == 1) ? g.Bt1 : g.Bt) + (size_t)nxt.pn * 256 * Kn * 2; }
+        unsigned voffN[2];
+#pragma unroll
+        for (int i = 0; i < 2; ++i) voffN[i] = (NSEG > 1) ? (unsigned)(Rr[i] * Kn + Cc[i]) * 2u : voffC[i];
+        const size_t hstepN = (NSEG > 1) ? (size_t)HALF * Kn * 2 : hstepC;
+        const int nt = Kc / BK;
         for (int t = 0; t < nt; t += 2) {
             const bool last = (t == nt - 2);
             const char* a1 = cA + (size_t)(t + 1) * kstep;
             const char* a2 = last ? nA : cA + (size_t)(t + 2) * kstep; const char* b2 = last ? nB : cB + (size_t)(t + 2) * kstep;
             const char* a3 = a2 + kstep; const char* b3 = b2 + kstep;
-            PG8_LDB(B0, 0, 0); PG8_SCHED; PG8_LDA(At, 0, 0); PG8_STAGE(PG8_SA(1, 1), a1 + hstep);
+            unsigned v2[2]; v2[0] = (NSEG > 1 && last) ? voffN[0] : voffC[0]; v2[1] = (NSEG > 1 && last) ? voffN[1] : voffC[1];
+            const size_t h2 = (NSEG > 1 && last) ? hstepN : hstepC;
+            PG8_LDB(B0, 0, 0); PG8_SCHED; PG8_LDA(At, 0, 0); PG8_STAGE(PG8_SA(1, 1), a1 + hstepC, voffC);
             PG8_WAIT_L(8); PG8_BAR; PG8_WAIT_L(0); PG8_MMA(0, 0, At, B0); PG8_BAR; PG8_SCHED;
-            PG8_LDB(B1, 0, 1); PG8_STAGE(PG8_SB(0, 0), b2);
+            PG8_LDB(B1, 0, 1); PG8_STAGE(PG8_SB(0, 0), b2, v2);
             PG8_BAR; PG8_WAIT_L(0); PG8_MMA(0, 1, At, B1); PG8_BAR;
-            PG8_LDA(At, 0, 1); PG8_STAGE(PG8_SA(0, 0), a2);
+            PG8_LDA(At, 0, 1); PG8_STAGE(PG8_SA(0, 0), a2, v2);
             PG8_BAR; PG8_WAIT_L(0); PG8_MMA(1, 0, At, B0); PG8_BAR; PG8_SCHED;
-            PG8_STAGE(PG8_SB(0, 1), b2 + hstep);
+            PG8_STAGE(PG8_SB(0, 1), b2 + h2, v2);
             PG8_WAIT_V(6); PG8_BAR; PG8_MMA(1, 1, At, B1); PG8_BAR;
-            PG8_LDB(B0, 1, 0); PG8_SCHED; PG8_LDA(At, 1, 0); PG8_STAGE(PG8_SA(0, 1), a2 + hstep);
+            PG8_LDB(B0, 1, 0); PG8_SCHED; PG8_LDA(At, 1, 0); PG8_STAGE(PG8_SA(0, 1), a2 + h2, v2);
             PG8_WAIT_L(8); PG8_BAR; PG8_WAIT_L(0); PG8_MMA(0, 0, At, B0); PG8_BAR; PG8_SCHED;
-            PG8_LDB(B1, 1, 1); PG8_STAGE(PG8_SB(1, 0), b3);
+            PG8_LDB(B1, 1, 1); PG8_STAGE(PG8_SB(1, 0), b3, v2);
             PG8_BAR; PG8_WAIT_L(0); PG8_MMA(0, 1, At, B1); PG8_BAR;
-            PG8_LDA(At, 1, 1); PG8_STAGE(PG8_SA(1, 0), a3);
+            PG8_LDA(At, 1, 1); PG8_STAGE(PG8_SA(1, 0), a3, v2);
             PG8_BAR; PG8_WAIT_L(0); PG8_MMA(1, 0, At, B0); PG8_BAR; PG8_SCHED;
-            PG8_STAGE(PG8_SB(1, 1), b3 + hstep);
+            PG8_STAGE(PG8_SB(1, 1), b3 + h2, v2);
             PG8_WAIT_V(6); PG8_BAR; PG8_MMA(1, 1, At, B1); PG8_BAR;
         }
-        E(acc, cur, wr, wc, fr, fq);
+        if constexpr (NSEG > 1) { if (seg + 1 < NSEG) E.mid(acc, cur, wr, wc, fr, fq); else E(acc, cur, wr, wc, fr, fq); }
+        else E(acc, cur, wr, wc, fr, fq);
         if (!has_next) break;
-#pragma unroll
-        for (int a = 0; a < 2; ++a)
-#pragma unroll
-            for (int b = 0; b < 2; ++b)
-#pragma unroll
-                for (int m = 0; m < 4; ++m)
-#pragma unroll
-                    for (int n = 0; n < 2; ++n) acc[a][b][m][n] = (f32x4){0.f, 0.f, 0.f, 0.f};
-        cur = nxt; cA = nA; cB = nB; ++ui;
+        if (NSEG == 1 || nseg == 0) {
+#pragma unroll
+            for (int a = 0; a < 2; ++a)
+#pragma unroll
+                for (int b = 0; b < 2; ++b)
+#pragma unroll
+                    for (int m = 0; m < 4; ++m)
+#pragma unroll
+                        for (int n = 0; n < 2; ++n) acc[a][b][m][n] = (f32x4){0.f, 0.f, 0.f, 0.f};
+            ++ti;
+        }
+        cur = nxt; cA = nA; cB = nB; seg = nseg;
+        if (NSEG > 1) { Kc = Kn; voffC[0] = voffN[0]; voffC[1] = voffN[1]; hstepC = hstepN; }
     }
     PG8_WAIT_V(0);
     if (wr == 0) PG8_BAR;
@@ -268,7 +286,7 @@
                 const int row = rowbase + ai * 128 + m * 16;
                 const f32x4 s0 = *(const f32x4*)(retss + ((size_t)row * 8 + head) * 8), s1 = *(const f32x4*)(retss + ((size_t)row * 8 + head) * 8 + 4);
                 const float ss = ((s0[0] + s0[1]) + (s0[2] + s0[3])) + ((s1[0] + s1[1]) + (s1[2] + s1[3]));
-                const float rs = 1.0f / sqrtf(ss * (1.0f / 512.0f) + 1e-6f);
+                const float rs = __builtin_amdgcn_rsqf(ss * (1.0f / 512.0f) + 1e-6f);
 #pragma unroll
                 for (int bj = 0; bj < 2; ++bj) {
                     const int col = u.pn * 256 + bj * 128 + wc * 32 + 8 * fq;
@@ -308,8 +326,26 @@
     }
 };
 
-struct EpiYRet {
-    float* U; const bf16_t* gates;
+struct EpiYMerge {
+    const bf16_t* gates; bf16_t* U2;
+    DI void mid(AccT& acc, const Unit& u, int wr, int wc, int fr, int fq) const {
+        const int rowbase = u.pm * 256 + wr * 64 + fr;
+#pragma unroll
+        for (int ai = 0; ai < 2; ++ai)
+#pragma unroll
+            for (int m = 0; m < 4; ++m) {
+                const int row = rowbase + ai * 128 + m * 16;
+#pragma unroll
+                for (int bj = 0; bj < 2; ++bj) {
+                    const int col = u.pn * 256 + bj * 128 + wc * 32 + 8 * fq;
+                    const u32x4 gr = *(const u32x4*)(gates + (size_t)row * 4096 + col), ga = *(const u32x4*)(gates + (size_t)row * 4096 + 2048 + col);
+                    const float r[8] = {bflo(gr.x), bfhi(gr.x), bflo(gr.y), bfhi(gr.y), bflo(gr.z), bfhi(gr.z), bflo(gr.w), bfhi(gr.w)};
+                    const float a[8] = {bflo(ga.x), bfhi(ga.x), bflo(ga.y), bfhi(ga.y), bflo(ga.z), bfhi(ga.z), bflo(ga.w), bfhi(ga.w)};
+#pragma unroll
+                    for (int j = 0; j < 4; ++j) { acc[ai][bj][m][0][j] *= r[j] * __builtin_amdgcn_rcpf(fmaxf(a[j], 1e-30f)); acc[ai][bj][m][1][j] *= r[4 + j] * __builtin_amdgcn_rcpf(fmaxf(a[4 + j], 1e-30f)); }
+                }
+            }
+    }
     DI void operator()(const AccT& acc, const Unit& u, int wr, int wc, int fr, int fq) const {
         const int rowbase = u.pm * 256 + wr * 64 + fr;
 #pragma unroll
@@ -320,33 +356,10 @@
 #pragma unroll
                 for (int bj = 0; bj < 2; ++bj) {
                     const int col = u.pn * 256 + bj * 128 + wc * 32 + 8 * fq;
-                    const u32x4 gg = *(const u32x4*)(gates + (size_t)row * 4096 + col);
+                    const u32x4 gg = *(const u32x4*)(gates + (size_t)row * 4096 + 2048 + col);
                     f32x4 o0 = acc[ai][bj][m][0], o1 = acc[ai][bj][m][1];
                     o0[0] *= bflo(gg.x); o0[1] *= bfhi(gg.x); o0[2] *= bflo(gg.y); o0[3] *= bfhi(gg.y);
                     o1[0] *= bflo(gg.z); o1[1] *= bfhi(gg.z); o1[2] *= bflo(gg.w); o1[3] *= bfhi(gg.w);
-                    float* pu = U + (size_t)row * 2048 + col; *(f32x4*)pu = o0; *(f32x4*)(pu + 4) = o1;
-                }
-            }
-    }
-};
-
-struct EpiYAtt {
-    const float* U; const bf16_t* gates; bf16_t* U2;
-    DI void operator()(const AccT& acc, const Unit& u, int wr, int wc, int fr, int fq) const {
-        const int rowbase = u.pm * 256 + wr * 64 + fr;
-#pragma unroll
-        for (int ai = 0; ai < 2; ++ai)
-#pragma unroll
-            for (int m = 0; m < 4; ++m) {
-                const int row = rowbase + ai * 128 + m * 16;
-#pragma unroll
-                for (int bj = 0; bj < 2; ++bj) {
-                    const int col = u.pn * 256 + bj * 128 + wc * 32 + 8 * fq;
-                    const u32x4 gg = *(const u32x4*)(gates + (size_t)row * 4096 + 2048 + col);
-                    const float* pu = U + (size_t)row * 2048 + col; const f32x4 u0 = *(const f32x4*)pu, u1 = *(const f32x4*)(pu + 4);
-                    f32x4 o0 = acc[ai][bj][m][0], o1 = acc[ai][bj][m][1];
-                    o0[0] = u0[0] + o0[0] * bflo(gg.x); o0[1] = u0[1] + o0[1] * bfhi(gg.x); o0[2] = u0[2] + o0[2] * bflo(gg.y); o0[3] = u0[3] + o0[3] * bfhi(gg.y);
-                    o1[0] = u1[0] + o1[0] * bflo(gg.z); o1[1] = u1[1] + o1[1] * bfhi(gg.z); o1[2] = u1[2] + o1[2] * bflo(gg.w); o1[3] = u1[3] + o1[3] * bfhi(gg.w);
                     *(u32x4*)(U2 + (size_t)row * 2048 + col) = pack8(o0, o1);
                 }
             }
@@ -355,9 +368,8 @@
 
 DI float gelu_tanh(float v) {
     const float uu = 0.7978845608028654f * (v + 0.044715f * v * v * v);
-    const float e = __expf(2.0f * uu);
-    const float th = 1.0f - 2.0f / (e + 1.0f);
-    return 0.5f * v * (1.0f + th);
+    const float e = __builtin_amdgcn_exp2f(2.8853900817779268f * uu);
+    return v - v * __builtin_amdgcn_rcpf(e + 1.0f);
 }
 struct EpiConvAct {
     const bf16_t* A; bf16_t* ACT; const float* conv_w; const float* conv_b;
@@ -534,16 +546,23 @@
 
 DI void phase_alpha(const Params& p) {
     bf16_t* att = (bf16_t*)(p.ws + WS_AQ); const float* lse = (const float*)(p.ws + WS_LSE);
-    const size_t total = (size_t)T_TOK * 288, stride = (size_t)gridDim.x * 512;
-    for (size_t idx = (size_t)blockIdx.x * 512 + threadIdx.x; idx < total; idx += stride) {
-        const int t = (int)(idx / 288), ch = (int)(idx % 288), head = ch >> 4, g = head / 6, j = head - 6 * g;
-        const float l0 = lse[(size_t)t * 18 + j], l1 = lse[(size_t)t * 18 + 6 + j], l2 = lse[(size_t)t * 18 + 12 + j];
+    const int lane = threadIdx.x & 63, wave = threadIdx.x >> 6;
+    for (int t = blockIdx.x * 8 + wave; t < T_TOK; t += gridDim.x * 8) {
+        const float l = lse[(size_t)t * 18 + (lane < 18 ? lane : 0)];
+        const int j = lane % 6;
+        const float l0 = __shfl(l, j), l1 = __shfl(l, 6 + j), l2 = __shfl(l, 12 + j);
         const float mm = fmaxf(l0, fmaxf(l1, l2)); const float e0 = __expf(l0 - mm), e1 = __expf(l1 - mm), e2 = __expf(l2 - mm);
-        const float al = (g == 0 ? e0 : (g == 1 ? e1 : e2)) / (e0 + e1 + e2);
-        u32x4* pa = (u32x4*)(att + (size_t)t * 2304 + ch * 8); const u32x4 w = *pa; u32x4 o;
-        o.x = cvt_pk_bf16(bflo(w.x) * al, bfhi(w.x) * al); o.y = cvt_pk_bf16(bflo(w.y) * al, bfhi(w.y) * al);
-        o.z = cvt_pk_bf16(bflo(w.z) * al, bfhi(w.z) * al); o.w = cvt_pk_bf16(bflo(w.w) * al, bfhi(w.w) * al);
-        *pa = o;
+        const float al_lane = __expf(l - mm) / (e0 + e1 + e2);
+        u32x4* row = (u32x4*)(att + (size_t)t * 2304);
+        u32x4 w[5];
+#pragma unroll
+        for (int k = 0; k < 5; ++k) { const int ch = lane + 64 * k; if (ch < 288) w[k] = row[ch]; }
+#pragma unroll
+        for (int k = 0; k < 5; ++k) { const int ch = lane + 64 * k; const float al = __shfl(al_lane, (ch < 288 ? ch : 0) >> 4);
+            if (ch < 288) { u32x4 o;
+                o.x = cvt_pk_bf16(bflo(w[k].x) * al, bfhi(w[k].x) * al); o.y = cvt_pk_bf16(bflo(w[k].y) * al, bfhi(w[k].y) * al);
+                o.z = cvt_pk_bf16(bflo(w[k].z) * al, bfhi(w[k].z) * al); o.w = cvt_pk_bf16(bflo(w[k].w) * al, bfhi(w[k].w) * al);
+                row[ch] = o; } }
     }
 }
 
@@ -556,9 +575,8 @@
         const int q5 = item >> 3, bh = (item & 7) * 4 + (q5 & 3), slice = q5 >> 2, b = bh >> 3, h = bh & 7;
         const float lg = log1pf(-exp2f(-5.0f - (float)h));
         const float gamma_c = expf(64.0f * lg);
-        float xq[4], xk[4];
-#pragma unroll
-        for (int i = 0; i < 4; ++i) { const int row = (tid + 512 * i) >> 5; xq[i] = expf(lg * (float)(row + 1)); xk[i] = expf(-lg * (float)(row + 1)); }
+        const float xv = expf(-lg * (float)((tid >> 3) + 1));
+        const float xo0 = expf(lg * (float)(32 * (w & 1) + fr + 1)), xo1 = expf(lg * (float)(32 * (w & 1) + 16 + fr + 1));
         const size_t tok0 = (size_t)b * SEQ;
         const bf16_t* qbase = rq + tok0 * 2048 + h * 256 + (tid & 31) * 8; const bf16_t* kbase = rk + tok0 * 2048 + h * 256 + (tid & 31) * 8;
         bf16_t* vbase = rv + tok0 * 4096 + h * 512 + slice * 64;
@@ -573,13 +591,10 @@
             pq[i] = *(const u32x4*)(qbase + (size_t)(64 * (c) + row) * 2048); pk[i] = *(const u32x4*)(kbase + (size_t)(64 * (c) + row) * 2048); } \
             pv = *(const u32x4*)(vbase + (size_t)(64 * (c) + (tid >> 3)) * 4096 + (tid & 7) * 8); } while (0)
 #define RET_STORE() do { _Pragma("unroll") for (int i = 0; i < 4; ++i) { const int e = tid + 512 * i, row = e >> 5, pc = e & 31; \
-            u32x4 o; o.x = cvt_pk_bf16(bflo(pq[i].x) * xq[i], bfhi(pq[i].x) * xq[i]); o.y = cvt_pk_bf16(bflo(pq[i].y) * xq[i], bfhi(pq[i].y) * xq[i]); \
-            o.z = cvt_pk_bf16(bflo(pq[i].z) * xq[i], bfhi(pq[i].z) * xq[i]); o.w = cvt_pk_bf16(bflo(pq[i].w) * xq[i], bfhi(pq[i].w) * xq[i]); \
-            *(LAS u32x4*)(Qs + row * 528 + pc * 16) = o; \
-            o.x = cvt_pk_bf16(bflo(pk[i].x) * xk[i], bfhi(pk[i].x) * xk[i]); o.y = cvt_pk_bf16(bflo(pk[i].y) * xk[i], bfhi(pk[i].y) * xk[i]); \
-            o.z = cvt_pk_bf16(bflo(pk[i].z) * xk[i], bfhi(pk[i].z) * xk[i]); o.w = cvt_pk_bf16(bflo(pk[i].w) * xk[i], bfhi(pk[i].w) * xk[i]); \
-            *(LAS u32x4*)(Ks + row * 528 + pc * 16) = o; } \
-            *(LAS u32x4*)(Vs + (tid >> 3) * 144 + (tid & 7) * 16) = pv; } while (0)
+            *(LAS u32x4*)(Qs + row * 528 + pc * 16) = pq[i]; *(LAS u32x4*)(Ks + row * 528 + pc * 16) = pk[i]; } \
+            { u32x4 o; o.x = cvt_pk_bf16(bflo(pv.x) * xv, bfhi(pv.x) * xv); o.y = cvt_pk_bf16(bflo(pv.y) * xv, bfhi(pv.y) * xv); \
+              o.z = cvt_pk_bf16(bflo(pv.z) * xv, bfhi(pv.z) * xv); o.w = cvt_pk_bf16(bflo(pv.w) * xv, bfhi(pv.w) * xv); \
+              *(LAS u32x4*)(Vs + (tid >> 3) * 144 + (tid & 7) * 16) = o; } } while (0)
         RET_LOAD(0); RET_STORE();
         __syncthreads();
         for (int c = 0; c < 128; ++c) {
@@ -635,7 +650,7 @@
                     for (int t = 0; t < 2; ++t) { const bf16x8 pf = *(const LAS bf16x8*)(Ps + (16 * (it0 + t) + fr) * 144 + (32 * ks + 8 * fq) * 2); oa[t] = mfma16(vf, pf, oa[t]); }
                 }
 #pragma unroll
-                for (int t = 0; t < 2; ++t) { const int iq = 16 * (it0 + t) + fr;
+                for (int t = 0; t < 2; ++t) { const int iq = 16 * (it0 + t) + fr; oa[t] *= (t == 0 ? xo0 : xo1);
                     u32x2 o; o.x = cvt_pk_bf16(oa[t][0], oa[t][1]); o.y = cvt_pk_bf16(oa[t][2], oa[t][3]);
                     *(u32x2*)(vbase + (size_t)(64 * c + iq) * 4096 + 16 * vt + 4 * fq) = o;
                     float ss = (oa[t][0] * oa[t][0] + oa[t][1] * oa[t][1]) + (oa[t][2] * oa[t][2] + oa[t][3] * oa[t][3]);
@@ -725,14 +740,33 @@
     }
 }
 
+
+constexpr size_t WS_BAR = 700000;
+DI void grid_barrier(unsigned* bar, unsigned& nbar) {
+    asm volatile("s_waitcnt vmcnt(0)" ::: "memory");
+    __syncthreads();
+    if (threadIdx.x == 0) {
+        __builtin_amdgcn_fence(__ATOMIC_RELEASE, "agent");
+        asm volatile("s_waitcnt vmcnt(0)" ::: "memory");
+        const unsigned target = (nbar + 1u) * gridDim.x;
+        __hip_atomic_fetch_add(bar, 1u, __ATOMIC_RELAXED, __HIP_MEMORY_SCOPE_AGENT);
+        while (__hip_atomic_load(bar, __ATOMIC_RELAXED, __HIP_MEMORY_SCOPE_AGENT) < target) __builtin_amdgcn_s_sleep(1);
+        __builtin_amdgcn_fence(__ATOMIC_ACQUIRE, "agent");
+        asm volatile("s_waitcnt vmcnt(0)" ::: "memory");
+    }
+    __syncthreads();
+    ++nbar;
+}
+
 constexpr int N_PHASES = 13;
 __global__ void __launch_bounds__(512, 2) mega(Params p) {
     extern __shared__ __attribute__((aligned(16))) unsigned char shm[];
     LAS unsigned char* lds = (LAS unsigned char*)shm;
     unsigned char* ws = p.ws;
     const int G = gridDim.x, c = blockIdx.x;
+    unsigned* bar = (unsigned*)(ws + WS_BAR); unsigned nbar = 0;
     if (p.ph_lo <= 0 && 0 < p.ph_hi) {
-        if (0 > p.ph_lo) cg::this_grid().sync();
+        if (0 > p.ph_lo) grid_barrier(bar, nbar);
 
 #if (PHMASK >> 0) & 1
             phase0(p, lds);
@@ -746,16 +780,16 @@
 #endif
     }
     if (p.ph_lo <= 2 && 2 < p.ph_hi) {
-        if (2 > p.ph_lo) cg::this_grid().sync();
+        if (2 > p.ph_lo) grid_barrier(bar, nbar);
 
 #if (PHMASK >> 2) & 1
-            pg8::Gemm g{(const bf16_t*)(ws + WS_H), (const bf16_t*)(ws + WS_WIN), T_TOK, 59 * 256, 2048}; pg8::StaticOrder S; S.init(T_TOK, 59 * 256, G, c, 32, 16);
+            pg8::Gemm g{(const bf16_t*)(ws + WS_H), (const bf16_t*)(ws + WS_WIN), T_TOK, 59 * 256, 2048, nullptr, nullptr, 0}; pg8::StaticOrder S; S.init(T_TOK, 59 * 256, G, c, 32, 16);
             EpiInProj E{(bf16_t*)(ws + WS_RQ), (bf16_t*)(ws + WS_RK), (bf16_t*)p.out, (bf16_t*)(ws + WS_AQ), (bf16_t*)(ws + WS_AK), (bf16_t*)(ws + WS_AV), p.pos};
-            pg8::gemm_phase(lds, g, S, E);
+            pg8::gemm_phase<1>(lds, g, S, E);
 #endif
     }
     if (p.ph_lo <= 3 && 3 < p.ph_hi) {
-        if (3 > p.ph_lo) cg::this_grid().sync();
+        if (3 > p.ph_lo) grid_barrier(bar, nbar);
 
 #if (PHMASK >> 3) & 1
             phase_retention(p, lds); __syncthreads();
@@ -765,77 +799,69 @@
 #endif
     }
     if (p.ph_lo <= 4 && 4 < p.ph_hi) {
-        if (4 > p.ph_lo) cg::this_grid().sync();
+        if (4 > p.ph_lo) grid_barrier(bar, nbar);
 
 #if (PHMASK >> 4) & 1
-            { pg8::Gemm g{(const bf16_t*)(ws + WS_H), (const bf16_t*)(ws + WS_WIN) + (size_t)8192 * 2048, T_TOK, 4096, 2048}; pg8::StaticOrder S; S.init(T_TOK, 4096, G, c);
-              EpiRetGate E{(bf16_t*)p.out, (const float*)(ws + WS_RETSS), p.ret_gain}; pg8::gemm_phase(lds, g, S, E); }
+            { pg8::Gemm g{(const bf16_t*)(ws + WS_H), (const bf16_t*)(ws + WS_WIN) + (size_t)8192 * 2048, T_TOK, 4096, 2048, nullptr, nullptr, 0}; pg8::StaticOrder S; S.init(T_TOK, 4096, G, c);
+              EpiRetGate E{(bf16_t*)p.out, (const float*)(ws + WS_RETSS), p.ret_gain}; pg8::gemm_phase<1>(lds, g, S, E); }
 #endif
 #if (PHMASK >> 14) & 1
-            { pg8::Gemm g{(const bf16_t*)(ws + WS_H), (const bf16_t*)(ws + WS_WGATE), T_TOK, 4096, 2048}; pg8::StaticOrder S; S.init(T_TOK, 4096, G, c);
-              EpiGates E{(bf16_t*)(ws + WS_GATES), p.b_gate}; pg8::gemm_phase(lds, g, S, E); }
+            { pg8::Gemm g{(const bf16_t*)(ws + WS_H), (const bf16_t*)(ws + WS_WGATE), T_TOK, 4096, 2048, nullptr, nullptr, 0}; pg8::StaticOrder S; S.init(T_TOK, 4096, G, c);
+              EpiGates E{(bf16_t*)(ws + WS_GATES), p.b_gate}; pg8::gemm_phase<1>(lds, g, S, E); }
 #endif
 #if (PHMASK >> 15) & 1
             phase_alpha(p);
 #endif
     }
     if (p.ph_lo <= 5 && 5 < p.ph_hi) {
-        if (5 > p.ph_lo) cg::this_grid().sync();
+        if (5 > p.ph_lo) grid_barrier(bar, nbar);
 
 #if (PHMASK >> 5) & 1
-            pg8::Gemm g{(const bf16_t*)p.out, (const bf16_t*)(ws + WS_WRET), T_TOK, 2048, 4096}; pg8::StaticOrder S; S.init(T_TOK, 2048, G, c);
-            EpiYRet E{(float*)(ws + WS_U), (const bf16_t*)(ws + WS_GATES)}; pg8::gemm_phase(lds, g, S, E);
-#endif
-    }
-    if (p.ph_lo <= 6 && 6 < p.ph_hi) {
-        if (6 > p.ph_lo) cg::this_grid().sync();
-
-#if (PHMASK >> 6) & 1
-            pg8::Gemm g{(const bf16_t*)(ws + WS_AQ), (const bf16_t*)(ws + WS_WATT), T_TOK, 2048, 2304}; pg8::StaticOrder S; S.init(T_TOK, 2048, G, c);
-            EpiYAtt E{(const float*)(ws + WS_U), (const bf16_t*)(ws + WS_GATES), (bf16_t*)(ws + WS_U2)}; pg8::gemm_phase(lds, g, S, E);
+            pg8::Gemm g{(const bf16_t*)p.out, (const bf16_t*)(ws + WS_WRET), T_TOK, 2048, 4096, (const bf16_t*)(ws + WS_AQ), (const bf16_t*)(ws + WS_WATT), 2304}; pg8::StaticOrder S; S.init(T_TOK, 2048, G, c);
+            EpiYMerge E{(const bf16_t*)(ws + WS_GATES), (bf16_t*)(ws + WS_U2)}; pg8::gemm_phase<2>(lds, g, S, E);
 #endif
     }
     if (p.ph_lo <= 7 && 7 < p.ph_hi) {
-        if (7 > p.ph_lo) cg::this_grid().sync();
+        if (7 > p.ph_lo) grid_barrier(bar, nbar);
 
 #if (PHMASK >> 7) & 1
-            pg8::Gemm g{(const bf16_t*)(ws + WS_U2), (const bf16_t*)(ws + WS_WMIX), T_TOK, 2048, 2048}; pg8::StaticOrder S; S.init(T_TOK, 2048, G, c);
-            EpiStoreBf16 E{(bf16_t*)(ws + WS_Y), 2048}; pg8::gemm_phase(lds, g, S, E);
+            pg8::Gemm g{(const bf16_t*)(ws + WS_U2), (const bf16_t*)(ws + WS_WMIX), T_TOK, 2048, 2048, nullptr, nullptr, 0}; pg8::StaticOrder S; S.init(T_TOK, 2048, G, c);
+            EpiStoreBf16 E{(bf16_t*)(ws + WS_Y), 2048}; pg8::gemm_phase<1>(lds, g, S, E);
 #endif
     }
     if (p.ph_lo <= 8 && 8 < p.ph_hi) {
-        if (8 > p.ph_lo) cg::this_grid().sync();
+        if (8 > p.ph_lo) grid_barrier(bar, nbar);
 
 #if (PHMASK >> 8) & 1
             phase_postmix(p);
 #endif
     }
     if (p.ph_lo <= 9 && 9 < p.ph_hi) {
-        if (9 > p.ph_lo) cg::this_grid().sync();
+        if (9 > p.ph_lo) grid_barrier(bar, nbar);
 
 #if (PHMASK >> 9) & 1
-            pg8::Gemm g{(const bf16_t*)(ws + WS_H2), (const bf16_t*)(ws + WS_WUP), T_TOK, FF, 2048}; pg8::StaticOrder S; S.init(T_TOK, FF, G, c);
-            EpiStoreBf16 E{(bf16_t*)(ws + WS_A), FF}; pg8::gemm_phase(lds, g, S, E);
+            pg8::Gemm g{(const bf16_t*)(ws + WS_H2), (const bf16_t*)(ws + WS_WUP), T_TOK, FF, 2048, nullptr, nullptr, 0}; pg8::StaticOrder S; S.init(T_TOK, FF, G, c);
+            EpiStoreBf16 E{(bf16_t*)(ws + WS_A), FF}; pg8::gemm_phase<1>(lds, g, S, E);
 #endif
     }
     if (p.ph_lo <= 10 && 10 < p.ph_hi) {
-        if (10 > p.ph_lo) cg::this_grid().sync();
+        if (10 > p.ph_lo) grid_barrier(bar, nbar);
 
 #if (PHMASK >> 10) & 1
-            pg8::Gemm g{(const bf16_t*)(ws + WS_H2), (const bf16_t*)(ws + WS_WUP) + (size_t)FF * 2048, T_TOK, FF, 2048}; pg8::StaticOrder S; S.init(T_TOK, FF, G, c);
-            EpiConvAct E{(const bf16_t*)(ws + WS_A), (bf16_t*)(ws + WS_ACT), p.conv_w, p.conv_b}; pg8::gemm_phase(lds, g, S, E);
+            pg8::Gemm g{(const bf16_t*)(ws + WS_H2), (const bf16_t*)(ws + WS_WUP) + (size_t)FF * 2048, T_TOK, FF, 2048, nullptr, nullptr, 0}; pg8::StaticOrder S; S.init(T_TOK, FF, G, c);
+            EpiConvAct E{(const bf16_t*)(ws + WS_A), (bf16_t*)(ws + WS_ACT), p.conv_w, p.conv_b}; pg8::gemm_phase<1>(lds, g, S, E);
 #endif
     }
     if (p.ph_lo <= 11 && 11 < p.ph_hi) {
-        if (11 > p.ph_lo) cg::this_grid().sync();
+        if (11 > p.ph_lo) grid_barrier(bar, nbar);
 
 #if (PHMASK >> 11) & 1
-            pg8::Gemm g{(const bf16_t*)(ws + WS_ACT), (const bf16_t*)(ws + WS_WDOWN), T_TOK, 2048, FF}; pg8::StaticOrder S; S.init(T_TOK, 2048, G, c);
-            EpiStoreBf16 E{(bf16_t*)(ws + WS_Y2), 2048}; pg8::gemm_phase(lds, g, S, E);
+            pg8::Gemm g{(const bf16_t*)(ws + WS_ACT), (const bf16_t*)(ws + WS_WDOWN), T_TOK, 2048, FF, nullptr, nullptr, 0}; pg8::StaticOrder S; S.init(T_TOK, 2048, G, c);
+            EpiStoreBf16 E{(bf16_t*)(ws + WS_Y2), 2048}; pg8::gemm_phase<1>(lds, g, S, E);
 #endif
     }
     if (p.ph_lo <= 12 && 12 < p.ph_hi) {
-        if (12 > p.ph_lo) cg::this_grid().sync();
+        if (12 > p.ph_lo) grid_barrier(bar, nbar);
 
 #if (PHMASK >> 12) & 1
             phase_final(p);
@@ -861,6 +887,7 @@
     p.w_mix = (const float*)d_in[12]; p.g_post_mix = (const float*)d_in[13]; p.g_pre_ffn = (const float*)d_in[14]; p.w_up = (const float*)d_in[15]; p.conv_w = (const float*)d_in[16]; p.conv_b = (const float*)d_in[17];
     p.w_down = (const float*)d_in[18]; p.g_post_ffn = (const float*)d_in[19];
     p.out = (float*)d_out; p.ws = (unsigned char*)d_ws;
+    if (hipMemsetAsync((char*)d_ws + WS_BAR, 0, 256, stream) != hipSuccess) { fprintf(stderr, "kernel_launch: memset failed\n"); return; }
 #if N_LAUNCH_PER_PHASE
     for (int ph = 0; ph < N_PHASES; ++ph) { p.ph_lo = ph; p.ph_hi = ph + 1; hipLaunchKernelGGL(mega, dim3(grid), dim3(512), LDS_BYTES, stream, p); }
 #else
```

New measurement: 7.726 ms. -4.3%, faster.
